# Performance work log

Hardware: AMD Instinct MI355X
Metric: run time of the kernel (lower is better)

The kernel has to match this reference:

```python
"""One inference step of a hybrid streaming encoder: YOCO-style dual path with S5 state-space layers (mixer A) followed by differential-attention layers (mixer B) that all read one shared K/V, Conformer macaron SwiGLU FFNs, DeepNorm post-LayerNorm, rotary positions and chunk-causal (CHUNK=64) masking.

Inputs:
  x_prompt      (BATCH, SEQ, D_MODEL)        first SEQ frames of BATCH new streams, positions 0..SEQ-1
  x_sample      (DEC_BATCH, DEC_SEQ, D_MODEL) next frames of DEC_BATCH running streams, positions PAST_LEN..PAST_LEN+DEC_SEQ-1
  cache_k       (DEC_BATCH, PAST_LEN, N_HEADS, 2, HEAD_DIM)  shared rotary keys (k1, k2) of the past frames
  cache_v       (DEC_BATCH, PAST_LEN, N_HEADS, V_DIM)        shared values of the past frames
  state_ssm_re  (N_A, DEC_BATCH, N_GROUPS, P_STATE)          real part of each S5 layer state
  state_ssm_im  (N_A, DEC_BATCH, N_GROUPS, P_STATE)          imaginary part of each S5 layer state
  followed by the weights.

Returns the tuple
  (y_prompt      (BATCH, SEQ, D_MODEL),
   y_sample      (DEC_BATCH, DEC_SEQ, D_MODEL),
   p_ssm_re      (N_A, BATCH, N_GROUPS, P_STATE)     final S5 states of the prompt streams,
   p_ssm_im      (N_A, BATCH, N_GROUPS, P_STATE),
   p_k           (BATCH, SEQ, N_HEADS, 2, HEAD_DIM)  shared K rows written by the prompt frames,
   p_v           (BATCH, SEQ, N_HEADS, V_DIM),
   s_ssm_re      (N_A, DEC_BATCH, N_GROUPS, P_STATE) updated S5 states of the sample streams,
   s_ssm_im      (N_A, DEC_BATCH, N_GROUPS, P_STATE),
   s_k           (DEC_BATCH, DEC_SEQ, N_HEADS, 2, HEAD_DIM) new shared K rows,
   s_v           (DEC_BATCH, DEC_SEQ, N_HEADS, V_DIM))
"""
import math
import jax
import jax.numpy as jnp
from jax import lax

D_MODEL = 1024
BATCH = 32
SEQ = 2048
DEPTH = 2
DEC_BATCH = 32
DEC_SEQ = 64
PAST_LEN = 4096

CHUNK = 64
N_A = DEPTH // 2
N_B = DEPTH - N_A
GROUP = 16
N_GROUPS = D_MODEL // GROUP
P_STATE = 64
HEAD_DIM = 64
V_DIM = 2 * HEAD_DIM
N_HEADS = D_MODEL // V_DIM
D_FF = ((8 * D_MODEL // 3 + 127) // 128) * 128
ROPE_THETA = 10000.0
Q_BLOCK = 128
ALPHA = (2 * DEPTH) ** 0.25
BETA = (8 * DEPTH) ** -0.25
LN_EPS = 1e-5
RMS_EPS = 1e-5


def layer_norm(x, g, b):
    xf = x.astype(jnp.float32)
    mu = jnp.mean(xf, axis=-1, keepdims=True)
    var = jnp.mean(jnp.square(xf - mu), axis=-1, keepdims=True)
    return ((xf - mu) * lax.rsqrt(var + LN_EPS) * g + b).astype(x.dtype)


def swiglu(x, w_in, w_out):
    a, gate = jnp.split(x @ w_in, 2, axis=-1)
    return (jax.nn.silu(a) * gate) @ w_out


def rope(x, pos):
    half = HEAD_DIM // 2
    inv = ROPE_THETA ** (-jnp.arange(half, dtype=jnp.float32) / half)
    ang = pos.astype(jnp.float32)[:, None] * inv[None, :]
    cos = jnp.cos(ang)[:, None, :]
    sin = jnp.sin(ang)[:, None, :]
    xf = x.astype(jnp.float32)
    x1, x2 = xf[..., :half], xf[..., half:]
    return jnp.concatenate([x1 * cos - x2 * sin, x1 * sin + x2 * cos], axis=-1).astype(x.dtype)


def s5_discretise(a_re, a_im, log_dt, b_re, b_im):
    f32 = jnp.float32
    lam_re = jnp.minimum(a_re.astype(f32), -1e-4)
    lam_im = a_im.astype(f32)
    dt = jnp.exp(log_dt.astype(f32))[:, None]
    mag = jnp.exp(lam_re * dt)
    lb_re = mag * jnp.cos(lam_im * dt)
    lb_im = mag * jnp.sin(lam_im * dt)
    den = lam_re * lam_re + lam_im * lam_im
    n_re = lb_re - 1.0
    c_re = (n_re * lam_re + lb_im * lam_im) / den
    c_im = (lb_im * lam_re - n_re * lam_im) / den
    b_re = b_re.astype(f32)
    b_im = b_im.astype(f32)
    bb_re = c_re[..., None] * b_re - c_im[..., None] * b_im
    bb_im = c_re[..., None] * b_im + c_im[..., None] * b_re
    return lb_re, lb_im, bb_re, bb_im


def complex_affine_combine(e1, e2):
    a1r, a1i, b1r, b1i = e1
    a2r, a2i, b2r, b2i = e2
    return (a2r * a1r - a2i * a1i,
            a2r * a1i + a2i * a1r,
            a2r * b1r - a2i * b1i + b2r,
            a2r * b1i + a2i * b1r + b2i)


def s5_mixer(x, h0_re, h0_im, a_re, a_im, log_dt, b_re, b_im, c_re, c_im, d_skip, w_glu):
    B, L, _ = x.shape
    f32 = jnp.float32
    lb_re, lb_im, bb_re, bb_im = s5_discretise(a_re, a_im, log_dt, b_re, b_im)
    c_re = c_re.astype(f32)
    c_im = c_im.astype(f32)
    blk = min(CHUNK, L)
    n_blk = L // blk
    u = x.astype(f32)
    u_blocks = u.reshape(B, n_blk, blk, N_GROUPS, GROUP).transpose(1, 0, 2, 3, 4)

    def block_step(carry, u_blk):
        h_re, h_im = carry
        bu_re = jnp.einsum('gpc,btgc->btgp', bb_re, u_blk)
        bu_im = jnp.einsum('gpc,btgc->btgp', bb_im, u_blk)
        bu_re = bu_re.at[:, 0].add(lb_re * h_re - lb_im * h_im)
        bu_im = bu_im.at[:, 0].add(lb_re * h_im + lb_im * h_re)
        a_r = jnp.broadcast_to(lb_re, bu_re.shape)
        a_i = jnp.broadcast_to(lb_im, bu_im.shape)
        _, _, hs_re, hs_im = lax.associative_scan(complex_affine_combine, (a_r, a_i, bu_re, bu_im), axis=1)
        y_blk = jnp.einsum('gcp,btgp->btgc', c_re, hs_re) - jnp.einsum('gcp,btgp->btgc', c_im, hs_im)
        return (hs_re[:, -1], hs_im[:, -1]), y_blk

    (h_re, h_im), y = lax.scan(block_step, (h0_re.astype(f32), h0_im.astype(f32)), u_blocks)
    y = y.transpose(1, 0, 2, 3, 4).reshape(B, L, D_MODEL) + d_skip.astype(f32) * u
    z = jax.nn.gelu(y).astype(x.dtype)
    out, gate = jnp.split(z @ w_glu, 2, axis=-1)
    return out * jax.nn.sigmoid(gate), h_re, h_im


def shared_kv(h, pos, w_kv):
    B, L, _ = h.shape
    k, v = jnp.split(h @ w_kv, 2, axis=-1)
    k = rope(k.reshape(B, L, 2 * N_HEADS, HEAD_DIM), pos).reshape(B, L, N_HEADS, 2, HEAD_DIM)
    return k, v.reshape(B, L, N_HEADS, V_DIM)


def diff_attend(q, q_pos, segments, lam):
    scale = HEAD_DIM ** -0.5
    scores = []
    for k, _, k_pos in segments:
        s = jnp.einsum('bqhmd,bkhmd->bhmqk', q, k).astype(jnp.float32) * scale
        visible = (k_pos[None, :] // CHUNK) <= (q_pos[:, None] // CHUNK)
        scores.append(jnp.where(visible, s, -1e30))
    p = jax.nn.softmax(jnp.concatenate(scores, axis=-1), axis=-1)
    p = p[:, :, 0] - lam * p[:, :, 1]
    out = 0.0
    start = 0
    for k, v, _ in segments:
        n = k.shape[1]
        out = out + jnp.einsum('bhqk,bkhe->bqhe', p[..., start:start + n].astype(v.dtype), v)
        start += n
    return out


def diff_attention(x, pos, k_sh, v_sh, k_past, v_past, pos_past, w_q, lam_vec, subln_g, w_o, layer_idx):
    B, L, _ = x.shape
    q = rope((x @ w_q).reshape(B, L, 2 * N_HEADS, HEAD_DIM), pos).reshape(B, L, N_HEADS, 2, HEAD_DIM)
    lam_init = 0.8 - 0.6 * math.exp(-0.3 * layer_idx)
    lv = lam_vec.astype(jnp.float32)
    lam = jnp.exp(jnp.sum(lv[0] * lv[1])) - jnp.exp(jnp.sum(lv[2] * lv[3])) + lam_init
    segments = [(k_sh, v_sh, pos)]
    if k_past is not None:
        segments = [(k_past, v_past, pos_past)] + segments
    if L <= Q_BLOCK:
        o = diff_attend(q, pos, segments, lam)
    else:
        n_qb = L // Q_BLOCK
        q_blocks = q.reshape(B, n_qb, Q_BLOCK, N_HEADS, 2, HEAD_DIM).transpose(1, 0, 2, 3, 4, 5)
        pos_blocks = pos.reshape(n_qb, Q_BLOCK)
        o = lax.map(lambda qp: diff_attend(qp[0], qp[1], segments, lam), (q_blocks, pos_blocks))
        o = o.transpose(1, 0, 2, 3, 4).reshape(B, L, N_HEADS, V_DIM)
    of = o.astype(jnp.float32)
    of = of * lax.rsqrt(jnp.mean(of * of, axis=-1, keepdims=True) + RMS_EPS) * subln_g * (1.0 - lam_init)
    return of.astype(x.dtype).reshape(B, L, D_MODEL) @ w_o


def run_trunk(x, pos, h0_re, h0_im, k_past, v_past, pos_past, w):
    new_re, new_im = [], []
    k_sh = v_sh = None
    for l in range(DEPTH):
        if l == N_A:
            k_sh, v_sh = shared_kv(x, pos, w['attn_w_kv'])
        g, b = w['ln_g'][l], w['ln_b'][l]
        x = layer_norm(ALPHA * x + 0.5 * swiglu(x, w['ffn_w_in'][l, 0], w['ffn_w_out'][l, 0]), g[0], b[0])
        if l < N_A:
            y, hr, hi = s5_mixer(x, h0_re[l], h0_im[l], w['ssm_a_re'][l], w['ssm_a_im'][l], w['ssm_log_dt'][l],
                                 w['ssm_b_re'][l], w['ssm_b_im'][l], w['ssm_c_re'][l], w['ssm_c_im'][l],
                                 w['ssm_d'][l], w['ssm_w_glu'][l])
            new_re.append(hr)
            new_im.append(hi)
        else:
            j = l - N_A
            y = diff_attention(x, pos, k_sh, v_sh, k_past, v_past, pos_past, w['attn_w_q'][j], w['attn_lam'][j],
                               w['attn_subln_g'][j], w['attn_w_o'][j], l)
        x = layer_norm(ALPHA * x + y, g[1], b[1])
        x = layer_norm(ALPHA * x + 0.5 * swiglu(x, w['ffn_w_in'][l, 1], w['ffn_w_out'][l, 1]), g[2], b[2])
    return x, jnp.stack(new_re), jnp.stack(new_im), k_sh, v_sh


def setup_inputs(seed: int = 0) -> dict:
    key = jax.random.key(seed)
    ks = jax.random.split(key, 24)
    f32 = jnp.float32

    def nrm(k, shape, s):
        return jax.random.normal(k, shape, f32) * s

    D = D_MODEL
    x_prompt = nrm(ks[0], (BATCH, SEQ, D), 1.0)
    x_sample = nrm(ks[1], (DEC_BATCH, DEC_SEQ, D), 1.0)
    cache_k = nrm(ks[2], (DEC_BATCH, PAST_LEN, N_HEADS, 2, HEAD_DIM), 1.0)
    cache_v = nrm(ks[3], (DEC_BATCH, PAST_LEN, N_HEADS, V_DIM), 1.0)
    state_ssm_re = nrm(ks[4], (N_A, DEC_BATCH, N_GROUPS, P_STATE), 0.1)
    state_ssm_im = nrm(ks[5], (N_A, DEC_BATCH, N_GROUPS, P_STATE), 0.1)
    ln_g = 1.0 + nrm(ks[6], (DEPTH, 3, D), 0.01)
    ln_b = nrm(ks[7], (DEPTH, 3, D), 0.01)
    ffn_w_in = nrm(ks[8], (DEPTH, 2, D, 2 * D_FF), D ** -0.5)
    ffn_w_out = nrm(ks[9], (DEPTH, 2, D_FF, D), (D_FF ** -0.5) * BETA)
    ssm_a_re = -0.5 + nrm(ks[10], (N_A, N_GROUPS, P_STATE), 0.01)
    ssm_a_im = math.pi * jnp.arange(P_STATE, dtype=f32) + nrm(ks[11], (N_A, N_GROUPS, P_STATE), 0.01)
    ssm_log_dt = jax.random.uniform(ks[12], (N_A, N_GROUPS), f32, math.log(1e-3), math.log(1e-1))
    ssm_b_re = nrm(ks[13], (N_A, N_GROUPS, P_STATE, GROUP), (2 * GROUP) ** -0.5)
    ssm_b_im = nrm(ks[14], (N_A, N_GROUPS, P_STATE, GROUP), (2 * GROUP) ** -0.5)
    ssm_c_re = nrm(ks[15], (N_A, N_GROUPS, GROUP, P_STATE), P_STATE ** -0.5)
    ssm_c_im = nrm(ks[16], (N_A, N_GROUPS, GROUP, P_STATE), P_STATE ** -0.5)
    ssm_d = nrm(ks[17], (N_A, D), 1.0)
    glu_scale = jnp.concatenate([jnp.full((D,), BETA, f32), jnp.ones((D,), f32)])
    ssm_w_glu = nrm(ks[18], (N_A, D, 2 * D), D ** -0.5) * glu_scale
    attn_w_q = nrm(ks[19], (N_B, D, D), D ** -0.5)
    kv_scale = jnp.concatenate([jnp.ones((D,), f32), jnp.full((D,), BETA, f32)])
    attn_w_kv = nrm(ks[20], (D, 2 * D), D ** -0.5) * kv_scale
    attn_lam = nrm(ks[21], (N_B, 4, HEAD_DIM), 0.1)
    attn_subln_g = 1.0 + nrm(ks[22], (N_B, V_DIM), 0.01)
    attn_w_o = nrm(ks[23], (N_B, D, D), (D ** -0.5) * BETA)
    return {'x_prompt': x_prompt, 'x_sample': x_sample, 'cache_k': cache_k, 'cache_v': cache_v,
            'state_ssm_re': state_ssm_re, 'state_ssm_im': state_ssm_im,
            'ln_g': ln_g, 'ln_b': ln_b, 'ffn_w_in': ffn_w_in, 'ffn_w_out': ffn_w_out,
            'ssm_a_re': ssm_a_re, 'ssm_a_im': ssm_a_im, 'ssm_log_dt': ssm_log_dt,
            'ssm_b_re': ssm_b_re, 'ssm_b_im': ssm_b_im, 'ssm_c_re': ssm_c_re, 'ssm_c_im': ssm_c_im,
            'ssm_d': ssm_d, 'ssm_w_glu': ssm_w_glu,
            'attn_w_q': attn_w_q, 'attn_w_kv': attn_w_kv, 'attn_lam': attn_lam,
            'attn_subln_g': attn_subln_g, 'attn_w_o': attn_w_o}


def reference(x_prompt, x_sample, cache_k, cache_v, state_ssm_re, state_ssm_im,
              ln_g, ln_b, ffn_w_in, ffn_w_out,
              ssm_a_re, ssm_a_im, ssm_log_dt, ssm_b_re, ssm_b_im, ssm_c_re, ssm_c_im, ssm_d, ssm_w_glu,
              attn_w_q, attn_w_kv, attn_lam, attn_subln_g, attn_w_o):
    w = {'ln_g': ln_g, 'ln_b': ln_b, 'ffn_w_in': ffn_w_in, 'ffn_w_out': ffn_w_out,
         'ssm_a_re': ssm_a_re, 'ssm_a_im': ssm_a_im, 'ssm_log_dt': ssm_log_dt,
         'ssm_b_re': ssm_b_re, 'ssm_b_im': ssm_b_im, 'ssm_c_re': ssm_c_re, 'ssm_c_im': ssm_c_im,
         'ssm_d': ssm_d, 'ssm_w_glu': ssm_w_glu,
         'attn_w_q': attn_w_q, 'attn_w_kv': attn_w_kv, 'attn_lam': attn_lam,
         'attn_subln_g': attn_subln_g, 'attn_w_o': attn_w_o}
    b_p, l_p, _ = x_prompt.shape
    pos_p = jnp.arange(l_p, dtype=jnp.int32)
    h0 = jnp.zeros((N_A, b_p, N_GROUPS, P_STATE), jnp.float32)
    y_prompt, p_ssm_re, p_ssm_im, p_k, p_v = run_trunk(x_prompt, pos_p, h0, h0, None, None, None, w)
    past = cache_k.shape[1]
    pos_past = jnp.arange(past, dtype=jnp.int32)
    pos_s = past + jnp.arange(x_sample.shape[1], dtype=jnp.int32)
    y_sample, s_ssm_re, s_ssm_im, s_k, s_v = run_trunk(x_sample, pos_s, state_ssm_re, state_ssm_im,
                                                       cache_k, cache_v, pos_past, w)
    return (y_prompt, y_sample, p_ssm_re, p_ssm_im, p_k, p_v, s_ssm_re, s_ssm_im, s_k, s_v)
```

## Files before the change

### kernel.hip

```cpp
#include <hip/hip_runtime.h>
#include <hip/hip_bf16.h>
#include <cstdio>
#include <cstdint>
#include <cmath>
#ifndef MK_ONE_LAUNCH
#define MK_ONE_LAUNCH 1
#endif
namespace pg8 {
#define PG8_LAS __attribute__((address_space(3)))
typedef unsigned short bf16_t;
typedef short bf16x8 __attribute__((ext_vector_type(8)));
typedef float f32x4 __attribute__((ext_vector_type(4)));
typedef unsigned u32x4 __attribute__((ext_vector_type(4)));
constexpr int BM = 256, BK = 64, HALF = 128, HTB = HALF * BK * 2  , STAGE_BYTES = 8 * HTB, NXCD = 8, WGM = 8;

__host__ __device__ __forceinline__ int lds_byte(int r, int c) { const int st = (r >> 4) * 2 + (c >> 5), rr = r & 15, cc = c & 31, ob = rr * 64 + cc * 2; return st * 1024 + (ob ^ (((ob >> 9) & 1) << 5)); }
__host__ __device__ __forceinline__ void stage_rc(int b, int& R, int& C) { const int st = b / 1024, sb = b % 1024, swz = sb ^ (((sb >> 9) & 1) << 5); R = (st >> 1) * 16 + swz / 64; C = (st & 1) * 32 + (swz % 64) / 2; }
__host__ __device__ __forceinline__ int perm32(int rho) { const int n = rho >> 4, i = rho & 15; return 8 * (i >> 2) + 4 * n + (i & 3); }

struct Unit { int pm, pn; };
struct Gemm { const bf16_t* A; const bf16_t* Bt; int M, N, K; };

struct StaticOrder {
    int nM, nN, nwg, G, c;
    __host__ __device__ void init(int M, int N, int G_, int c_) { nM = M / BM; nN = N / BM; nwg = nM * nN; G = G_; c = c_; }
    __host__ __device__ bool next(int i, Unit& u) const {
        const long L = (long)i * G + c; if (L >= nwg) return false;
        int wgid = (int)L; { const int q = nwg / NXCD, r = nwg % NXCD, xcd = wgid % NXCD, off = wgid / NXCD; wgid = (xcd < r ? xcd * (q + 1) : r * (q + 1) + (xcd - r) * q) + off; }
        const int nig = WGM * nN, gid = wgid / nig, fm = gid * WGM, gsz = (nM - fm) < WGM ? (nM - fm) : WGM;
        u.pm = fm + ((wgid % nig) % gsz); u.pn = (wgid % nig) / gsz; return true;
    }
    __device__ __forceinline__ void a_ready(const Unit&) const {}
    __device__ __forceinline__ void done(const Unit&) const {}
};

__device__ __forceinline__ unsigned cvt_pk_bf16(float lo, float hi) { unsigned r; asm volatile("v_cvt_pk_bf16_f32 %0, %1, %2" : "=v"(r) : "v"(lo), "v"(hi)); return r; }
typedef float f32x2 __attribute__((ext_vector_type(2)));
__device__ __forceinline__ float bf_lo(unsigned w) { return __uint_as_float(w << 16); }
__device__ __forceinline__ float bf_hi(unsigned w) { return __uint_as_float(w & 0xffff0000u); }
__device__ __forceinline__ float sigm(float a) { return __builtin_amdgcn_rcpf(1.f + __builtin_amdgcn_exp2f(-1.4426950408889634f * a)); }
constexpr float ALPHA_RES = 1.41421356237309515f;
#define PROBE_ATOM_OFF (5 * 2 * 67584)
constexpr float ST_S1 = 1048576.f, ST_S2 = 65536.f;
struct RowStat { float mean, rstd; };
__device__ __forceinline__ float ll2f(long long v) { return (float)(int)(v >> 32) * 4294967296.f + (float)(unsigned)v; }
__device__ __forceinline__ RowStat row_stat(const long long* st, int row) {
    typedef long long ll2 __attribute__((ext_vector_type(2)));
    const ll2 s = *(const ll2*)(st + 2 * (size_t)row);
    RowStat r; r.mean = ll2f(s.x) * (1.f / (ST_S1 * 1024.f)); const float ex2 = ll2f(s.y) * (1.f / (ST_S2 * 1024.f));
    r.rstd = __builtin_amdgcn_rsqf(ex2 - r.mean * r.mean + 1e-5f); return r;
}
__device__ __forceinline__ void stat_add(long long* st, int row, float ps, float pss, int fq) {
    ps += __shfl_xor(ps, 16); pss += __shfl_xor(pss, 16); ps += __shfl_xor(ps, 32); pss += __shfl_xor(pss, 32);
    if (fq == 0) {
        __hip_atomic_fetch_add(st + 2 * (size_t)row, (long long)(int)__builtin_rintf(ps * ST_S1), __ATOMIC_RELAXED, __HIP_MEMORY_SCOPE_AGENT);
        __hip_atomic_fetch_add(st + 2 * (size_t)row + 1, (long long)(int)__builtin_rintf(pss * ST_S2), __ATOMIC_RELAXED, __HIP_MEMORY_SCOPE_AGENT);
    }
#if defined(PROBE_ATOM2)
    if (fq == 0) {
        __hip_atomic_fetch_add(st + 2 * (size_t)row + PROBE_ATOM_OFF, (long long)(int)__builtin_rintf(ps * ST_S1), __ATOMIC_RELAXED, __HIP_MEMORY_SCOPE_AGENT);
        __hip_atomic_fetch_add(st + 2 * (size_t)row + 1 + PROBE_ATOM_OFF, (long long)(int)__builtin_rintf(pss * ST_S2), __ATOMIC_RELAXED, __HIP_MEMORY_SCOPE_AGENT);
    }
#endif
}
struct LnIn { const long long* st; const float* c1; const float* c2; };

template <bool LNIN> struct EpiSwiglu {
    static constexpr bool PERM = true, AFTER_DRAIN = false;
    bf16_t* H; int ldh; LnIn ln;
    __device__ __forceinline__ void operator()(const f32x4 (&acc)[2][2][4][2], const Unit& u, int wr, int wc, int fr, int fq) const {
        const int row0 = u.pm * BM + wr * 64 + fr, col0 = u.pn * HALF + wc * 32 + 8 * fq, pc0 = u.pn * BM + wc * 32 + 8 * fq;
        f32x4 c1a[2], c2a[2], c1g[2], c2g[2];
        if (LNIN) {
#pragma unroll
            for (int n = 0; n < 2; ++n) { c1a[n] = *(const f32x4*)(ln.c1 + pc0 + 4 * n); c2a[n] = *(const f32x4*)(ln.c2 + pc0 + 4 * n); c1g[n] = *(const f32x4*)(ln.c1 + pc0 + HALF + 4 * n); c2g[n] = *(const f32x4*)(ln.c2 + pc0 + HALF + 4 * n); }
        }
#pragma unroll
        for (int ai = 0; ai < 2; ++ai)
#pragma unroll
            for (int m = 0; m < 4; ++m) {
                const int row = row0 + ai * HALF + m * 16;
                RowStat rs{0.f, 1.f}; if (LNIN) rs = row_stat(ln.st, row);
                float h[8];
#pragma unroll
                for (int n = 0; n < 2; ++n)
#pragma unroll
                    for (int i = 0; i < 4; ++i) { float a = acc[ai][0][m][n][i], g = acc[ai][1][m][n][i];
                        if (LNIN) { a = rs.rstd * (a - rs.mean * c1a[n][i]) + c2a[n][i]; g = rs.rstd * (g - rs.mean * c1g[n][i]) + c2g[n][i]; }
                        h[4 * n + i] = a * sigm(a) * g; }
                u32x4 w; w.x = cvt_pk_bf16(h[0], h[1]); w.y = cvt_pk_bf16(h[2], h[3]); w.z = cvt_pk_bf16(h[4], h[5]); w.w = cvt_pk_bf16(h[6], h[7]);
                *(u32x4*)(H + (size_t)row * ldh + col0) = w;
            }
    }
};
struct LnRes { const long long* st; const float* g; const float* b; };
template <bool LNRES, bool STATS> struct EpiResid {
    static constexpr bool PERM = true, AFTER_DRAIN = false;
    const bf16_t* X; bf16_t* T; float s; LnRes lr; long long* st_out;
    __device__ __forceinline__ void operator()(const f32x4 (&acc)[2][2][4][2], const Unit& u, int wr, int wc, int fr, int fq) const {
        const int row0 = u.pm * BM + wr * 64 + fr, col0 = u.pn * BM + wc * 32 + 8 * fq;
        f32x4 gv[2][2], bv[2][2];
        if (LNRES) {
#pragma unroll
            for (int bj = 0; bj < 2; ++bj)
#pragma unroll
                for (int n = 0; n < 2; ++n) { gv[bj][n] = *(const f32x4*)(lr.g + col0 + bj * HALF + 4 * n); bv[bj][n] = *(const f32x4*)(lr.b + col0 + bj * HALF + 4 * n); }
        }
#pragma unroll
        for (int ai = 0; ai < 2; ++ai)
#pragma unroll
            for (int m = 0; m < 4; ++m) {
                const int row = row0 + ai * HALF + m * 16;
                RowStat rs{0.f, 1.f}; if (LNRES) rs = row_stat(lr.st, row);
                float ps = 0.f, pss = 0.f;
#pragma unroll
                for (int bj = 0; bj < 2; ++bj) {
                    const size_t off = (size_t)row * 1024 + col0 + bj * HALF;
                    const u32x4 xv = *(const u32x4*)(X + off);
                    float x[8] = {bf_lo(xv.x), bf_hi(xv.x), bf_lo(xv.y), bf_hi(xv.y), bf_lo(xv.z), bf_hi(xv.z), bf_lo(xv.w), bf_hi(xv.w)};
                    float t[8];
#pragma unroll
                    for (int n = 0; n < 2; ++n)
#pragma unroll
                        for (int i = 0; i < 4; ++i) { float xx = x[4 * n + i]; if (LNRES) xx = (xx - rs.mean) * rs.rstd * gv[bj][n][i] + bv[bj][n][i];
                            const float tt = ALPHA_RES * xx + s * acc[ai][bj][m][n][i]; t[4 * n + i] = tt; ps += tt; pss += tt * tt; }
                    u32x4 w; w.x = cvt_pk_bf16(t[0], t[1]); w.y = cvt_pk_bf16(t[2], t[3]); w.z = cvt_pk_bf16(t[4], t[5]); w.w = cvt_pk_bf16(t[6], t[7]);
                    *(u32x4*)(T + off) = w;
                }
                if (STATS) stat_add(st_out, row, ps, pss, fq);
            }
    }
};
struct EpiGlu {
    static constexpr bool PERM = true, AFTER_DRAIN = false;
    const bf16_t* X; bf16_t* T; LnRes lr; long long* st_out;
    __device__ __forceinline__ void operator()(const f32x4 (&acc)[2][2][4][2], const Unit& u, int wr, int wc, int fr, int fq) const {
        const int row0 = u.pm * BM + wr * 64 + fr, col0 = u.pn * HALF + wc * 32 + 8 * fq;
        f32x4 gv[2], bv[2];
#pragma unroll
        for (int n = 0; n < 2; ++n) { gv[n] = *(const f32x4*)(lr.g + col0 + 4 * n); bv[n] = *(const f32x4*)(lr.b + col0 + 4 * n); }
#pragma unroll
        for (int ai = 0; ai < 2; ++ai)
#pragma unroll
            for (int m = 0; m < 4; ++m) {
                const int row = row0 + ai * HALF + m * 16;
                const RowStat rs = row_stat(lr.st, row);
                const size_t off = (size_t)row * 1024 + col0;
                const u32x4 xv = *(const u32x4*)(X + off);
                float x[8] = {bf_lo(xv.x), bf_hi(xv.x), bf_lo(xv.y), bf_hi(xv.y), bf_lo(xv.z), bf_hi(xv.z), bf_lo(xv.w), bf_hi(xv.w)};
                float t[8], ps = 0.f, pss = 0.f;
#pragma unroll
                for (int n = 0; n < 2; ++n)
#pragma unroll
                    for (int i = 0; i < 4; ++i) { const float xx = (x[4 * n + i] - rs.mean) * rs.rstd * gv[n][i] + bv[n][i];
                        const float tt = ALPHA_RES * xx + acc[ai][0][m][n][i] * sigm(acc[ai][1][m][n][i]); t[4 * n + i] = tt; ps += tt; pss += tt * tt; }
                u32x4 w; w.x = cvt_pk_bf16(t[0], t[1]); w.y = cvt_pk_bf16(t[2], t[3]); w.z = cvt_pk_bf16(t[4], t[5]); w.w = cvt_pk_bf16(t[6], t[7]);
                *(u32x4*)(T + off) = w;
                stat_add(st_out, row, ps, pss, fq);
            }
    }
};
struct EpiQ {
    static constexpr bool PERM = true, AFTER_DRAIN = false;
    bf16_t* Q; const float* rc; const float* rs; float qscale; LnIn ln;
    __device__ __forceinline__ void operator()(const f32x4 (&acc)[2][2][4][2], const Unit& u, int wr, int wc, int fr, int fq) const {
        const int row0 = u.pm * BM + wr * 64 + fr, hh = 4 * u.pn + wc, pc0 = u.pn * BM + wc * 32 + 8 * fq;
        f32x4 c1a[2], c2a[2], c1g[2], c2g[2];
#pragma unroll
        for (int n = 0; n < 2; ++n) { c1a[n] = *(const f32x4*)(ln.c1 + pc0 + 4 * n); c2a[n] = *(const f32x4*)(ln.c2 + pc0 + 4 * n); c1g[n] = *(const f32x4*)(ln.c1 + pc0 + HALF + 4 * n); c2g[n] = *(const f32x4*)(ln.c2 + pc0 + HALF + 4 * n); }
#pragma unroll
        for (int ai = 0; ai < 2; ++ai)
#pragma unroll
            for (int m = 0; m < 4; ++m) {
                const int row = row0 + ai * HALF + m * 16;
                const int pos = row < 65536 ? (row & 2047) : 4096 + ((row - 65536) & 63);
                const RowStat st = row_stat(ln.st, row);
                float lo[8], hi[8];
#pragma unroll
                for (int n = 0; n < 2; ++n) {
                    const f32x4 c = *(const f32x4*)(rc + pos * 32 + 8 * fq + 4 * n), s = *(const f32x4*)(rs + pos * 32 + 8 * fq + 4 * n);
#pragma unroll
                    for (int i = 0; i < 4; ++i) { const float x1 = st.rstd * (acc[ai][0][m][n][i] - st.mean * c1a[n][i]) + c2a[n][i], x2 = st.rstd * (acc[ai][1][m][n][i] - st.mean * c1g[n][i]) + c2g[n][i];
                        lo[4 * n + i] = (x1 * c[i] - x2 * s[i]) * qscale; hi[4 * n + i] = (x1 * s[i] + x2 * c[i]) * qscale; }
                }
                bf16_t* dst = Q + (size_t)row * 1024 + 64 * hh + 8 * fq;
                u32x4 w; w.x = cvt_pk_bf16(lo[0], lo[1]); w.y = cvt_pk_bf16(lo[2], lo[3]); w.z = cvt_pk_bf16(lo[4], lo[5]); w.w = cvt_pk_bf16(lo[6], lo[7]);
                *(u32x4*)dst = w;
                w.x = cvt_pk_bf16(hi[0], hi[1]); w.y = cvt_pk_bf16(hi[2], hi[3]); w.z = cvt_pk_bf16(hi[4], hi[5]); w.w = cvt_pk_bf16(hi[6], hi[7]);
                *(u32x4*)(dst + 32) = w;
            }
    }
};
struct EpiKV {
    static constexpr bool PERM = true, AFTER_DRAIN = false;
    bf16_t *KBp, *VBp, *KCp, *VCp;
    float *pk, *pv, *sk, *sv;
    const float* rc; const float* rs; LnIn ln;
    __device__ __forceinline__ void operator()(const f32x4 (&acc)[2][2][4][2], const Unit& u, int wr, int wc, int fr, int fq) const {
        const int row0 = u.pm * BM + wr * 64 + fr, pc0 = u.pn * BM + wc * 32 + 8 * fq; const bool isk = u.pn < 4;
        f32x4 c1a[2], c2a[2], c1g[2], c2g[2];
#pragma unroll
        for (int n = 0; n < 2; ++n) { c1a[n] = *(const f32x4*)(ln.c1 + pc0 + 4 * n); c2a[n] = *(const f32x4*)(ln.c2 + pc0 + 4 * n); c1g[n] = *(const f32x4*)(ln.c1 + pc0 + HALF + 4 * n); c2g[n] = *(const f32x4*)(ln.c2 + pc0 + HALF + 4 * n); }
#pragma unroll
        for (int ai = 0; ai < 2; ++ai)
#pragma unroll
            for (int m = 0; m < 4; ++m) {
                const int row = row0 + ai * HALF + m * 16; const bool pr = row < 65536; const int rs_ = row - 65536;
                const int pos = pr ? (row & 2047) : 4096 + (rs_ & 63);
                const size_t brow = pr ? (size_t)row : (size_t)((rs_ >> 6) * 4160 + 4096 + (rs_ & 63));
                const size_t frow = pr ? (size_t)row : (size_t)rs_;
                const RowStat st = row_stat(ln.st, row);
                float v0[8], v1[8];
#pragma unroll
                for (int n = 0; n < 2; ++n)
#pragma unroll
                    for (int i = 0; i < 4; ++i) { v0[4 * n + i] = st.rstd * (acc[ai][0][m][n][i] - st.mean * c1a[n][i]) + c2a[n][i]; v1[4 * n + i] = st.rstd * (acc[ai][1][m][n][i] - st.mean * c1g[n][i]) + c2g[n][i]; }
                if (isk) {
                    const int hh = 4 * u.pn + wc;
                    float lo[8], hi[8];
#pragma unroll
                    for (int n = 0; n < 2; ++n) {
                        const f32x4 c = *(const f32x4*)(rc + pos * 32 + 8 * fq + 4 * n), s = *(const f32x4*)(rs + pos * 32 + 8 * fq + 4 * n);
#pragma unroll
                        for (int i = 0; i < 4; ++i) { lo[4 * n + i] = v0[4 * n + i] * c[i] - v1[4 * n + i] * s[i]; hi[4 * n + i] = v0[4 * n + i] * s[i] + v1[4 * n + i] * c[i]; }
                    }
                    bf16_t* dst = (pr ? KBp : KCp) + brow * 1024 + 64 * hh + 8 * fq;
                    u32x4 w; w.x = cvt_pk_bf16(lo[0], lo[1]); w.y = cvt_pk_bf16(lo[2], lo[3]); w.z = cvt_pk_bf16(lo[4], lo[5]); w.w = cvt_pk_bf16(lo[6], lo[7]);
                    *(u32x4*)dst = w;
                    w.x = cvt_pk_bf16(hi[0], hi[1]); w.y = cvt_pk_bf16(hi[2], hi[3]); w.z = cvt_pk_bf16(hi[4], hi[5]); w.w = cvt_pk_bf16(hi[6], hi[7]);
                    *(u32x4*)(dst + 32) = w;
                    float* fd = (pr ? pk : sk) + frow * 1024 + 64 * hh + 8 * fq;
                    *(f32x4*)fd = (f32x4){lo[0], lo[1], lo[2], lo[3]}; *(f32x4*)(fd + 4) = (f32x4){lo[4], lo[5], lo[6], lo[7]};
                    *(f32x4*)(fd + 32) = (f32x4){hi[0], hi[1], hi[2], hi[3]}; *(f32x4*)(fd + 36) = (f32x4){hi[4], hi[5], hi[6], hi[7]};
                } else {
                    const int col0 = (u.pn - 4) * BM + wc * 32 + 8 * fq;
                    u32x4 w; w.x = cvt_pk_bf16(v0[0], v0[1]); w.y = cvt_pk_bf16(v0[2], v0[3]); w.z = cvt_pk_bf16(v0[4], v0[5]); w.w = cvt_pk_bf16(v0[6], v0[7]);
                    *(u32x4*)((pr ? VBp : VCp) + brow * 1024 + col0) = w;
                    w.x = cvt_pk_bf16(v1[0], v1[1]); w.y = cvt_pk_bf16(v1[2], v1[3]); w.z = cvt_pk_bf16(v1[4], v1[5]); w.w = cvt_pk_bf16(v1[6], v1[7]);
                    *(u32x4*)((pr ? VBp : VCp) + brow * 1024 + col0 + HALF) = w;
                    float* fd = (pr ? pv : sv) + frow * 1024 + col0;
                    *(f32x4*)fd = (f32x4){v0[0], v0[1], v0[2], v0[3]}; *(f32x4*)(fd + 4) = (f32x4){v0[4], v0[5], v0[6], v0[7]};
                    *(f32x4*)(fd + HALF) = (f32x4){v1[0], v1[1], v1[2], v1[3]}; *(f32x4*)(fd + HALF + 4) = (f32x4){v1[4], v1[5], v1[6], v1[7]};
                }
            }
    }
};
template <class Epi, class Sched, bool ALIGN_EPI = false, bool SP2 = false>
__device__ __forceinline__ void gemm_phase(PG8_LAS unsigned char* lds, const Gemm g, const Sched& S, const Epi& E) {
    const int tid = threadIdx.x, wid = __builtin_amdgcn_readfirstlane(tid >> 6), lane = tid & 63, wr = wid >> 2, wc = wid & 3, fr = lane & 15, fq = lane >> 4;
    const int K = g.K, nt = K / BK;
    unsigned voffA[2], voffB[2];
#pragma unroll
    for (int i = 0; i < 2; ++i) { int R, C; stage_rc(tid * 16 + i * 8192, R, C); const int Rb = Epi::PERM ? ((R & ~31) + perm32(R & 31)) : R;
        voffA[i] = (unsigned)(R * K + C) * 2u; voffB[i] = (unsigned)(Rb * K + C) * 2u; }
    const size_t kstep = (size_t)(BK * 2);
    const size_t hstep = (size_t)HALF * K * 2;
    const size_t tstep = 2 * hstep;
    const unsigned ldsw = (unsigned)wid * 1024u;
    const int aoff = lds_byte(wr * 64 + fr, fq * 8), boff = lds_byte(wc * 32 + fr, fq * 8);
#define PG8_SA(b, h) (((b) * 2 + (h)) * HTB)
#define PG8_SB(b, h) ((4 + (b) * 2 + (h)) * HTB)
#define PG8_STAGE(bufoff, gbase, voff) do { _Pragma("unroll") for (int _i = 0; _i < 2; ++_i) \
        __builtin_amdgcn_global_load_lds((const unsigned*)((const char*)(gbase) + (voff)[_i]), (PG8_LAS unsigned*)(lds + (bufoff) + ldsw + _i * 8192), 16, 0, 0); } while (0)
#define PG8_LDA(dst, b, h) do { _Pragma("unroll") for (int m = 0; m < 4; ++m) _Pragma("unroll") for (int k = 0; k < 2; ++k) dst[m][k] = *(const PG8_LAS bf16x8*)(lds + PG8_SA(b, h) + aoff + m * 2048 + k * 1024); } while (0)
#define PG8_LDB(dst, b, h) do { _Pragma("unroll") for (int n = 0; n < 2; ++n) _Pragma("unroll") for (int k = 0; k < 2; ++k) dst[n][k] = *(const PG8_LAS bf16x8*)(lds + PG8_SB(b, h) + boff + n * 2048 + k * 1024); } while (0)
#define PG8_MMA(ai, bj, At, Bt) do { __builtin_amdgcn_s_setprio(1); _Pragma("unroll") for (int m = 0; m < 4; ++m) _Pragma("unroll") for (int n = 0; n < 2; ++n) _Pragma("unroll") for (int k = 0; k < 2; ++k) \
        acc[ai][bj][m][n] = __builtin_amdgcn_mfma_f32_16x16x32_bf16(Bt[n][k], At[m][k], acc[ai][bj][m][n], 0, 0, 0); __builtin_amdgcn_s_setprio(0); } while (0)
#define PG8_WAIT_V(n) asm volatile("s_waitcnt vmcnt(" #n ")" ::: "memory")
#define PG8_WAIT_L(n) asm volatile("s_waitcnt lgkmcnt(" #n ")" ::: "memory")
#define PG8_BAR __builtin_amdgcn_s_barrier()
#define PG8_SCHED __builtin_amdgcn_sched_barrier(0)
    Unit cur, nxt; int ui = 0;
    if (!S.next(0, cur)) return;
    f32x4 acc[2][2][4][2];
#pragma unroll
    for (int a = 0; a < 2; ++a)
#pragma unroll
        for (int b = 0; b < 2; ++b)
#pragma unroll
            for (int m = 0; m < 4; ++m)
#pragma unroll
                for (int n = 0; n < 2; ++n) acc[a][b][m][n] = (f32x4){0.f, 0.f, 0.f, 0.f};
    bf16x8 At[4][2], B0[2][2], B1[2][2];
    const char* cA = (const char*)g.A + (size_t)cur.pm * tstep; const char* cB = (const char*)g.Bt + (size_t)cur.pn * tstep;
    S.a_ready(cur);
    if constexpr (SP2) {
        PG8_STAGE(PG8_SB(0, 0), cB, voffB); PG8_STAGE(PG8_SB(0, 1), cB + hstep, voffB); PG8_STAGE(PG8_SA(0, 0), cA, voffA); PG8_STAGE(PG8_SA(0, 1), cA + hstep, voffA);
        if (wr == 1) PG8_BAR;
        PG8_WAIT_V(2); PG8_BAR;
        PG8_STAGE(PG8_SB(1, 0), cB + kstep, voffB); PG8_STAGE(PG8_SA(1, 0), cA + kstep, voffA); PG8_STAGE(PG8_SB(1, 1), cB + hstep + kstep, voffB);
        PG8_WAIT_V(6); PG8_BAR;
    } else {
        PG8_STAGE(PG8_SB(0, 0), cB, voffB); PG8_STAGE(PG8_SA(0, 0), cA, voffA); PG8_STAGE(PG8_SB(0, 1), cB + hstep, voffB); PG8_STAGE(PG8_SA(0, 1), cA + hstep, voffA);
        if (wr == 1) PG8_BAR;
        PG8_WAIT_V(4); PG8_BAR;
        PG8_STAGE(PG8_SB(1, 0), cB + kstep, voffB); PG8_STAGE(PG8_SA(1, 0), cA + kstep, voffA); PG8_STAGE(PG8_SB(1, 1), cB + hstep + kstep, voffB);
        PG8_WAIT_V(6); PG8_BAR;
    }
    for (;;) {
        const bool has_next = S.next(ui + 1, nxt);
        const char* nA = has_next ? (const char*)g.A + (size_t)nxt.pm * tstep : cA; const char* nB = has_next ? (const char*)g.Bt + (size_t)nxt.pn * tstep : cB;
        for (int t = 0; t < nt; t += 2) {
            const bool last = (t == nt - 2);
            const char* a1 = cA + (size_t)(t + 1) * kstep;
            const char* a2 = last ? nA : cA + (size_t)(t + 2) * kstep; const char* b2 = last ? nB : cB + (size_t)(t + 2) * kstep;
            const char* a3 = a2 + kstep; const char* b3 = b2 + kstep;
            if (last && has_next) S.a_ready(nxt);
            if constexpr (SP2) {
            PG8_LDB(B0, 0, 0); PG8_LDB(B1, 0, 1); PG8_SCHED; PG8_LDA(At, 0, 0); PG8_STAGE(PG8_SA(1, 1), a1 + hstep, voffA);
            PG8_WAIT_V(8); PG8_WAIT_L(0); PG8_BAR; PG8_MMA(0, 0, At, B0); PG8_MMA(0, 1, At, B1); PG8_BAR; PG8_SCHED;
            PG8_LDA(At, 0, 1); PG8_STAGE(PG8_SB(0, 0), b2, voffB); PG8_STAGE(PG8_SB(0, 1), b2 + hstep, voffB); PG8_STAGE(PG8_SA(0, 0), a2, voffA);
            PG8_WAIT_V(8); PG8_WAIT_L(0); PG8_BAR; PG8_MMA(1, 0, At, B0); PG8_MMA(1, 1, At, B1); PG8_BAR; PG8_SCHED;
            PG8_LDB(B0, 1, 0); PG8_LDB(B1, 1, 1); PG8_SCHED; PG8_LDA(At, 1, 0); PG8_STAGE(PG8_SA(0, 1), a2 + hstep, voffA);
            PG8_WAIT_V(8); PG8_WAIT_L(0); PG8_BAR; PG8_MMA(0, 0, At, B0); PG8_MMA(0, 1, At, B1); PG8_BAR; PG8_SCHED;
            PG8_LDA(At, 1, 1); PG8_STAGE(PG8_SB(1, 0), b3, voffB); PG8_STAGE(PG8_SB(1, 1), b3 + hstep, voffB); PG8_STAGE(PG8_SA(1, 0), a3, voffA);
            PG8_WAIT_V(8); PG8_WAIT_L(0); PG8_BAR; PG8_MMA(1, 0, At, B0); PG8_MMA(1, 1, At, B1); PG8_BAR; PG8_SCHED;
            } else {
            PG8_LDB(B0, 0, 0); PG8_SCHED; PG8_LDA(At, 0, 0); PG8_STAGE(PG8_SA(1, 1), a1 + hstep, voffA);
            PG8_WAIT_L(8); PG8_BAR; PG8_WAIT_L(0); PG8_MMA(0, 0, At, B0); PG8_BAR; PG8_SCHED;
            PG8_LDB(B1, 0, 1); PG8_STAGE(PG8_SB(0, 0), b2, voffB);
            PG8_BAR; PG8_WAIT_L(0); PG8_MMA(0, 1, At, B1); PG8_BAR;
            PG8_LDA(At, 0, 1); PG8_STAGE(PG8_SA(0, 0), a2, voffA);
            PG8_BAR; PG8_WAIT_L(0); PG8_MMA(1, 0, At, B0); PG8_BAR; PG8_SCHED;
            PG8_STAGE(PG8_SB(0, 1), b2 + hstep, voffB);
            PG8_WAIT_V(6); PG8_BAR; PG8_MMA(1, 1, At, B1); PG8_BAR;
            PG8_LDB(B0, 1, 0); PG8_SCHED; PG8_LDA(At, 1, 0); PG8_STAGE(PG8_SA(0, 1), a2 + hstep, voffA);
            PG8_WAIT_L(8); PG8_BAR; PG8_WAIT_L(0); PG8_MMA(0, 0, At, B0); PG8_BAR; PG8_SCHED;
            PG8_LDB(B1, 1, 1); PG8_STAGE(PG8_SB(1, 0), b3, voffB);
            PG8_BAR; PG8_WAIT_L(0); PG8_MMA(0, 1, At, B1); PG8_BAR;
            PG8_LDA(At, 1, 1); PG8_STAGE(PG8_SA(1, 0), a3, voffA);
            PG8_BAR; PG8_WAIT_L(0); PG8_MMA(1, 0, At, B0); PG8_BAR; PG8_SCHED;
            PG8_STAGE(PG8_SB(1, 1), b3 + hstep, voffB);
            PG8_WAIT_V(6); PG8_BAR; PG8_MMA(1, 1, At, B1); PG8_BAR;
            }
        }
        if constexpr (ALIGN_EPI) { if (wr == 0) PG8_BAR; }
        if constexpr (!Epi::AFTER_DRAIN) { E(acc, cur, wr, wc, fr, fq); S.done(cur); }
        if (!has_next) break;
#pragma unroll
        for (int a = 0; a < 2; ++a)
#pragma unroll
            for (int b = 0; b < 2; ++b)
#pragma unroll
                for (int m = 0; m < 4; ++m)
#pragma unroll
                    for (int n = 0; n < 2; ++n) acc[a][b][m][n] = (f32x4){0.f, 0.f, 0.f, 0.f};
        cur = nxt; cA = nA; cB = nB; ++ui;
        if constexpr (ALIGN_EPI) { if (wr == 1) PG8_BAR; }
    }
    PG8_WAIT_V(0);
    if constexpr (!ALIGN_EPI) { if (wr == 0) PG8_BAR; }
    PG8_BAR;
    if constexpr (Epi::AFTER_DRAIN) { E.fused(acc, cur, wr, wc, fr, fq, lds, wid, lane); S.done(cur); }
#undef PG8_SA
#undef PG8_SB
#undef PG8_STAGE
#undef PG8_LDA
#undef PG8_LDB
#undef PG8_MMA
#undef PG8_WAIT_V
#undef PG8_WAIT_L
#undef PG8_BAR
#undef PG8_SCHED
}
}
#ifndef PG8_SP2
#define PG8_SP2 true
#endif
namespace attn_body {
using bf16=__hip_bfloat16;
using bf16x8=__attribute__((ext_vector_type(8)))short;
using s16x4=__attribute__((ext_vector_type(4)))short;
using f32x16=__attribute__((ext_vector_type(16)))float;
using u32x4=__attribute__((ext_vector_type(4)))unsigned;
constexpr int D=64,DM=1024;
constexpr int NW=8,QBLK=32,KVBLK=64;
__device__ __forceinline__ int crow(int r,int hi){return (r&3)+8*(r>>2)+4*hi;}
#define SBAR() __builtin_amdgcn_sched_barrier(0)
constexpr int NSLOT=3, SLOTB=8192, RSLOT=2*SLOTB;
constexpr int LDS_K=0, LDS_V=NSLOT*RSLOT, LDS_WS=2*NSLOT*RSLOT, LDS_OST=LDS_WS+NW*64*4, LDS_BYTES=LDS_OST+NW*4096;
constexpr float C2=0.125f*1.4426950408889634f;
__device__ __forceinline__ void glds16(const void*gsrc,unsigned lds_dst){unsigned keep;
  asm volatile("s_mov_b32 %0, m0\n\ts_mov_b32 m0, %2\n\ts_nop 0\n\tglobal_load_lds_dwordx4 %1, off\n\ts_mov_b32 m0, %0":"=&s"(keep):"v"(gsrc),"s"(lds_dst):"memory");}
__device__ __forceinline__ void glds16s(const void*sbase,unsigned voff,unsigned lds_dst){unsigned keep;
  asm volatile("s_mov_b32 %0, m0\n\ts_mov_b32 m0, %3\n\ts_nop 4\n\tglobal_load_lds_dwordx4 %1, %2\n\ts_mov_b32 m0, %0":"=&s"(keep):"v"(voff),"s"(sbase),"s"(lds_dst):"memory");}
__device__ __forceinline__ const char* uni64(const void*p){ const unsigned long long v=(unsigned long long)p; const unsigned lo=__builtin_amdgcn_readfirstlane((unsigned)v),hi=__builtin_amdgcn_readfirstlane((unsigned)(v>>32)); return (const char*)(((unsigned long long)hi<<32)|lo); }
__device__ __forceinline__ float max3f(float a,float b,float c){float r;asm("v_max3_f32 %0, %1, %2, %3":"=v"(r):"v"(a),"v"(b),"v"(c));return r;}
__device__ __forceinline__ float max2f(float a,float b){float r;asm("v_max_f32_e32 %0, %1, %2":"=v"(r):"v"(a),"v"(b));return r;}
__device__ __forceinline__ float fadd_s(float a,float b){float r;asm("v_add_f32_e32 %0, %1, %2":"=v"(r):"v"(a),"v"(b));return r;}
__device__ __forceinline__ float fsub_s(float a,float b){float r;asm("v_sub_f32_e32 %0, %1, %2":"=v"(r):"v"(a),"v"(b));return r;}
typedef float f32x2_t __attribute__((ext_vector_type(2))); typedef __bf16 bf16x2_t __attribute__((ext_vector_type(2)));
__device__ __forceinline__ unsigned cvtpk_s(float lo,float hi){f32x2_t v={lo,hi};bf16x2_t b=__builtin_convertvector(v,bf16x2_t);return __builtin_bit_cast(unsigned,b);}
#define WAIT_BAR(N) asm volatile("s_waitcnt vmcnt(" #N ") lgkmcnt(0)\n\ts_barrier":::"memory")

__device__ __forceinline__ void qkt(f32x16&p0,f32x16&p1,const char*Kslot,const bf16x8*qr,const f32x16&negm,int r32,int hi){
  const char*kb=Kslot+hi*1024+r32*16;
  #pragma unroll
  for(int d0=0;d0<4;++d0){
    const bf16x8 b0=*reinterpret_cast<const bf16x8*>(kb+d0*2048);
    const bf16x8 b1=*reinterpret_cast<const bf16x8*>(kb+d0*2048+512);
    if(d0==0){p0=__builtin_amdgcn_mfma_f32_32x32x16_bf16(b0,qr[0],negm,0,0,0);p1=__builtin_amdgcn_mfma_f32_32x32x16_bf16(b1,qr[0],negm,0,0,0);}
    else{p0=__builtin_amdgcn_mfma_f32_32x32x16_bf16(b0,qr[d0],p0,0,0,0);p1=__builtin_amdgcn_mfma_f32_32x32x16_bf16(b1,qr[d0],p1,0,0,0);}}
}
typedef __attribute__((address_space(3))) const char* lds_cptr;
typedef short v4i16_t __attribute__((ext_vector_type(4)));
__device__ __forceinline__ void kload8(bf16x8*kf,lds_cptr kp){
  kf[0]=*(const __attribute__((address_space(3))) bf16x8*)(kp);      kf[1]=*(const __attribute__((address_space(3))) bf16x8*)(kp+512);
  kf[2]=*(const __attribute__((address_space(3))) bf16x8*)(kp+2048); kf[3]=*(const __attribute__((address_space(3))) bf16x8*)(kp+2560);
  kf[4]=*(const __attribute__((address_space(3))) bf16x8*)(kp+4096); kf[5]=*(const __attribute__((address_space(3))) bf16x8*)(kp+4608);
  kf[6]=*(const __attribute__((address_space(3))) bf16x8*)(kp+6144); kf[7]=*(const __attribute__((address_space(3))) bf16x8*)(kp+6656);
}
__device__ __forceinline__ void kload2(bf16x8*kf,lds_cptr kp,int j){ kf[2*j]=*(const __attribute__((address_space(3))) bf16x8*)(kp+j*2048); kf[2*j+1]=*(const __attribute__((address_space(3))) bf16x8*)(kp+j*2048+512); }
__device__ __forceinline__ s16x4 vtr(lds_cptr p){ return __builtin_bit_cast(s16x4,__builtin_amdgcn_ds_read_tr16_b64_v4i16((__attribute__((address_space(3))) v4i16_t*)p)); }
__device__ __forceinline__ float rowmax(const f32x16&p0,const f32x16&p1){
  float a=max3f(p0[0],p0[1],p1[0]),b=max3f(p0[2],p0[3],p1[1]);a=max3f(a,p1[2],p1[3]);
  #pragma unroll
  for(int r=4;r<16;r+=4){a=max3f(a,p0[r],p0[r+1]);b=max3f(b,p0[r+2],p0[r+3]);a=max3f(a,p1[r],p1[r+1]);b=max3f(b,p1[r+2],p1[r+3]);}
  const float m=max2f(a,b);
  auto rr=__builtin_amdgcn_permlane32_swap(__float_as_uint(m),__float_as_uint(m),false,false);
  return max2f(__uint_as_float(rr[0]),__uint_as_float(rr[1]));
}
__device__ __forceinline__ void pv(f32x16*o,int vb,bf16x8 pa0,bf16x8 pa1,bf16x8 pa2,bf16x8 pa3){
  #pragma unroll
  for(int d0=0;d0<2;++d0){s16x4 lo[4],hi[4];
    #pragma unroll
    for(int ks=0;ks<4;++ks){
      asm volatile("ds_read_b64_tr_b16 %0,%1 offset:%c2":"=&v"(lo[ks]):"v"(vb),"i"(d0*4096+ks*1024):"memory");
      asm volatile("ds_read_b64_tr_b16 %0,%1 offset:%c2":"=&v"(hi[ks]):"v"(vb),"i"(d0*4096+ks*1024+512):"memory");}
    asm volatile("s_waitcnt lgkmcnt(0)":::"memory");SBAR();
    #define PK(k) (bf16x8){lo[k][0],lo[k][1],lo[k][2],lo[k][3],hi[k][0],hi[k][1],hi[k][2],hi[k][3]}
    o[d0]=__builtin_amdgcn_mfma_f32_32x32x16_bf16(pa0,PK(0),o[d0],0,0,0);
    o[d0]=__builtin_amdgcn_mfma_f32_32x32x16_bf16(pa1,PK(1),o[d0],0,0,0);
    o[d0]=__builtin_amdgcn_mfma_f32_32x32x16_bf16(pa2,PK(2),o[d0],0,0,0);
    o[d0]=__builtin_amdgcn_mfma_f32_32x32x16_bf16(pa3,PK(3),o[d0],0,0,0);
    #undef PK
  }
}

#ifndef ATTN_STORE16
#define ATTN_STORE16(p,v) (*(u32x4*)(p)=(v))
#endif
template<int THRL> __device__ __forceinline__ void attn_unit(const bf16*Qw,const bf16*__restrict__ Kh,const bf16*__restrict__ Vh,bf16*Ow,int NTr,char*shm){
  const int tid=threadIdx.x,lane=tid&63,r32=lane&31,hi=lane>>5; const int wid=__builtin_amdgcn_readfirstlane(tid>>6);
  const int wm=wid>>2, wv=(wid>>1)&1;
  const unsigned lds0=(unsigned)(uintptr_t)shm;
  float*wsf=(float*)(shm+LDS_WS)+wid*64;
  const char*Kb=uni64(Kh); const char*Vb=uni64(Vh);
  const unsigned kvoff=(unsigned)((lane*DM+wid*8)*2);
  const unsigned vvoff=(unsigned)(((16*(wid&3)+(lane>>2))*DM+(wid>>2)*32+(lane&3)*8)*2);
  const unsigned kdst=lds0+LDS_K+wid*1024, vdst=lds0+LDS_V+wid*1024;
  const int NT=(NTr<=4)?4:((NTr+1)&~1); const int tmax=NTr-1;
  #define TCL(t) (((t)<tmax)?(t):tmax)
  #define DMA_K(t,slot) do{ const char*b_=Kb+(long)TCL(t)*(KVBLK*DM*2); glds16s(b_,kvoff,(unsigned)__builtin_amdgcn_readfirstlane(kdst+(slot))); glds16s(b_+128,kvoff,(unsigned)__builtin_amdgcn_readfirstlane(kdst+SLOTB+(slot))); }while(0)
  #define DMA_V(t,slot) do{ const char*b_=Vb+(long)TCL(t)*(KVBLK*DM*2); glds16s(b_,vvoff,(unsigned)__builtin_amdgcn_readfirstlane(vdst+(slot))); glds16s(b_+128,vvoff,(unsigned)__builtin_amdgcn_readfirstlane(vdst+SLOTB+(slot))); }while(0)
  const int vb0=(int)(lds0+LDS_V)+wv*SLOTB+((lane>>4)&1)*32+(lane&3)*8+(4*hi+((lane&15)>>2))*64;
  const char*Kbase=shm+LDS_K+wm*SLOTB; bf16x8 kf[8];
  const lds_cptr shm3=(lds_cptr)shm; const lds_cptr kp0=shm3+LDS_K+wm*SLOTB+hi*1024+r32*16; const lds_cptr vp0=shm3+LDS_V+wv*SLOTB+((lane>>4)&1)*32+(lane&3)*8+(4*hi+((lane&15)>>2))*64;
  DMA_K(0,0);DMA_V(0,0);DMA_K(1,RSLOT);
  bf16x8 qr[4];
  #pragma unroll
  for(int d0=0;d0<4;++d0)qr[d0]=*reinterpret_cast<const bf16x8*>(&Qw[(long)r32*DM+d0*16+hi*8]);
  float mhat=0.f,l_reg=0.f;f32x16 o[2];o[0]=f32x16{};o[1]=f32x16{};f32x16 negm; _Pragma("unroll") for(int r_=0;r_<16;++r_){ float z_; asm volatile("v_mov_b32 %0, 0":"=v"(z_)); negm[r_]=z_; }
  #define CMASK(P0,P1,t) do{ if((t)>=NTr){ _Pragma("unroll") for(int r_=0;r_<16;++r_){P0[r_]=-INFINITY;P1[r_]=-INFINITY;} } }while(0)
  bool resc=false;
  #define START(P0,P1) do{ const float rm=rowmax(P0,P1); resc=false; \
    { const float dl=rm; mhat=fadd_s(mhat,dl); \
      _Pragma("unroll") for(int r=0;r<16;++r){P0[r]=fsub_s(P0[r],dl);P1[r]=fsub_s(P1[r],dl);} \
      _Pragma("unroll") for(int r=0;r<16;++r)negm[r]=-mhat; asm volatile("":"+v"(negm)); } \
    _Pragma("unroll") for(int r=0;r<16;++r)P0[r]=__builtin_amdgcn_exp2f(P0[r]); }while(0)
  #define RESC() do{ if(resc){ asm volatile("s_waitcnt lgkmcnt(0)":::"memory"); \
      _Pragma("unroll") for(int d_=0;d_<2;++d_) _Pragma("unroll") for(int r=0;r<16;++r)o[d_][r]*=wsf[crow(r,hi)]; } }while(0)
  f32x16 pA0,pA1,pB0,pB1;
  int sl_prev=0,sl_cur=0,sl_next=RSLOT;
  #define ROT() do{sl_prev=sl_cur;sl_cur=sl_next;sl_next=(sl_next==(NSLOT-1)*RSLOT)?0:sl_next+RSLOT;}while(0)
  DMA_K(2,2*RSLOT);
  WAIT_BAR(6);
  qkt(pA0,pA1,Kbase,qr,negm,r32,hi);asm volatile("s_nop 15\n\ts_nop 7":"+v"(pA0),"+v"(pA1));
  START(pA0,pA1);
  _Pragma("unroll") for(int r=0;r<16;++r)pA1[r]=__builtin_amdgcn_exp2f(pA1[r]);
  WAIT_BAR(0);
  DMA_K(3,0);DMA_V(1,RSLOT);
  ROT();
  kload8(kf,kp0+sl_cur);
  WAIT_BAR(4);
  s16x4 vlo[8],vhi[8]; u32x4 pw0,pw1,pw2,pw3;
  #define PKW(P,B) cvtpk_s(P[B],P[B+1])
  #define PAF(k) __builtin_bit_cast(bf16x8,pw##k)
  #define VFR(i) (bf16x8){vlo[i][0],vlo[i][1],vlo[i][2],vlo[i][3],vhi[i][0],vhi[i][1],vhi[i][2],vhi[i][3]}
  #define PIN(x) asm volatile("":"+v"(x))
  #define MX3(a,b,c) __builtin_fmaxf(__builtin_fmaxf((a),(b)),(c))
  #define GAPA(MF,A0,A1,A2,A3,W0,W1,PW) do{ MF; sacc+=A0; sacc+=A1; sacc+=A2; sacc+=A3; PIN(sacc); W0; W1; PIN(PW); SBAR(); }while(0)
  #define EX(v) __builtin_amdgcn_exp2f(v)
  #define GAPB(MF,X,B) do{ MF; X[B]=EX(X[B]); X[B+1]=EX(X[B+1]); X[B+2]=EX(X[B+2]); X[B+3]=EX(X[B+3]); PIN(X); SBAR(); }while(0)
  #define VRD(i) do{ vlo[i]=vtr(vp_+(((i)>>2)*4096+((i)&3)*1024)); vhi[i]=vtr(vp_+(((i)>>2)*4096+((i)&3)*1024+512)); }while(0)
  #define KRD(G,j) do{ if(G){ kload2(kf,kp0+sl_next,j); SBAR(); } }while(0)
  #define STEP(C0,C1,P0,P1,t,GK,GV,GL) do{ SBAR(); \
    const lds_cptr vp_=vp0+sl_prev; \
    VRD(0); SBAR(); float sacc=(P0[0]+P0[1]); \
    GAPA(C0=__builtin_amdgcn_mfma_f32_32x32x16_bf16(kf[0],qr[0],negm,0,0,0), P0[2],P0[3],P0[4],P0[5],     pw0[0]=PKW(P0,0), pw0[1]=PKW(P0,2), pw0); \
    VRD(4); SBAR(); GAPA(C1=__builtin_amdgcn_mfma_f32_32x32x16_bf16(kf[1],qr[0],negm,0,0,0), P0[6],P0[7],P0[8],P0[9],     pw0[2]=PKW(P0,4), pw0[3]=PKW(P0,6), pw0); \
    VRD(1); SBAR(); GAPA(C0=__builtin_amdgcn_mfma_f32_32x32x16_bf16(kf[2],qr[1],C0,0,0,0),   P0[10],P0[11],P0[12],P0[13], pw1[0]=PKW(P0,8), pw1[1]=PKW(P0,10), pw1); \
    VRD(5); SBAR(); GAPA(C1=__builtin_amdgcn_mfma_f32_32x32x16_bf16(kf[3],qr[1],C1,0,0,0),   P0[14],P0[15],P1[0],P1[1],   pw1[2]=PKW(P0,12),pw1[3]=PKW(P0,14), pw1); \
    VRD(2); SBAR(); GAPA(C0=__builtin_amdgcn_mfma_f32_32x32x16_bf16(kf[4],qr[2],C0,0,0,0),   P1[2],P1[3],P1[4],P1[5],     pw2[0]=PKW(P1,0), pw2[1]=PKW(P1,2), pw2); \
    VRD(6); SBAR(); GAPA(C1=__builtin_amdgcn_mfma_f32_32x32x16_bf16(kf[5],qr[2],C1,0,0,0),   P1[6],P1[7],P1[8],P1[9],     pw2[2]=PKW(P1,4), pw2[3]=PKW(P1,6), pw2); \
    VRD(3); SBAR(); GAPA(C0=__builtin_amdgcn_mfma_f32_32x32x16_bf16(kf[6],qr[3],C0,0,0,0),   P1[10],P1[11],P1[12],P1[13], pw3[0]=PKW(P1,8), pw3[1]=PKW(P1,10), pw3); \
    VRD(7); SBAR(); GAPA(C1=__builtin_amdgcn_mfma_f32_32x32x16_bf16(kf[7],qr[3],C1,0,0,0),   P1[14],P1[15],0.f,0.f,       pw3[2]=PKW(P1,12),pw3[3]=PKW(P1,14), pw3); \
    l_reg+=sacc; \
    if(GK){DMA_K((t)+3,sl_cur);} if(GV){DMA_V((t)+1,sl_next);} \
    CMASK(C0,C1,t); \
    { float a=MX3(C0[0],C0[1],C1[0]),b=MX3(C0[2],C0[3],C1[1]); a=MX3(a,C1[2],C1[3]); \
      _Pragma("unroll") for(int r=4;r<16;r+=4){a=MX3(a,C0[r],C0[r+1]);b=MX3(b,C0[r+2],C0[r+3]);a=MX3(a,C1[r],C1[r+1]);b=MX3(b,C1[r+2],C1[r+3]);} \
      float rm=__builtin_fmaxf(a,b); { auto rr=__builtin_amdgcn_permlane32_swap(__float_as_uint(rm),__float_as_uint(rm),false,false); rm=__builtin_fmaxf(__uint_as_float(rr[0]),__uint_as_float(rr[1])); } \
      resc=false; \
      if(__builtin_expect(__any(rm>(float)THRL),0)){ const float dl=__builtin_fmaxf(rm,0.f); mhat+=dl; \
        _Pragma("unroll") for(int r=0;r<16;++r){C0[r]-=dl;C1[r]-=dl;} \
        _Pragma("unroll") for(int r=0;r<16;++r)negm[r]=-mhat; asm volatile("":"+v"(negm)); \
        const float f=__builtin_amdgcn_exp2f(-dl); l_reg*=f; if(hi==0)wsf[r32]=f; resc=true; } } \
    SBAR(); \
    GAPB(o[0]=__builtin_amdgcn_mfma_f32_32x32x16_bf16(PAF(0),VFR(0),o[0],0,0,0), C0,0); \
    GAPB(o[1]=__builtin_amdgcn_mfma_f32_32x32x16_bf16(PAF(0),VFR(4),o[1],0,0,0), C0,4); \
    KRD(GL,0); GAPB(o[0]=__builtin_amdgcn_mfma_f32_32x32x16_bf16(PAF(1),VFR(1),o[0],0,0,0), C0,8); \
    KRD(GL,1); GAPB(o[1]=__builtin_amdgcn_mfma_f32_32x32x16_bf16(PAF(1),VFR(5),o[1],0,0,0), C0,12); \
    KRD(GL,2); GAPB(o[0]=__builtin_amdgcn_mfma_f32_32x32x16_bf16(PAF(2),VFR(2),o[0],0,0,0), C1,0); \
    KRD(GL,3); GAPB(o[1]=__builtin_amdgcn_mfma_f32_32x32x16_bf16(PAF(2),VFR(6),o[1],0,0,0), C1,4); \
    GAPB(o[0]=__builtin_amdgcn_mfma_f32_32x32x16_bf16(PAF(3),VFR(3),o[0],0,0,0), C1,8); \
    GAPB(o[1]=__builtin_amdgcn_mfma_f32_32x32x16_bf16(PAF(3),VFR(7),o[1],0,0,0), C1,12); \
    }while(0)
  int t=1;
  #undef CMASK
  #define CMASK(P0,P1,t) do{}while(0)
  for(;t+5<NT;t+=2){
    STEP(pB0,pB1,pA0,pA1,t,true,true,true);     WAIT_BAR(4); RESC(); ROT();
    STEP(pA0,pA1,pB0,pB1,t+1,true,true,true);   WAIT_BAR(4); RESC(); ROT();
  }
  #undef CMASK
  #define CMASK(P0,P1,t) do{ if((t)>=NTr){ _Pragma("unroll") for(int r_=0;r_<16;++r_){P0[r_]=-INFINITY;P1[r_]=-INFINITY;} } }while(0)
  #define ENDW(tt) do{ if((tt)+3<NT){WAIT_BAR(4);} else if((tt)+2<NT){WAIT_BAR(2);} else {WAIT_BAR(0);} }while(0)
  for(;t+1<NT;t+=2){
    STEP(pB0,pB1,pA0,pA1,t,(t+3<NT),(t+1<NT),(t+1<NT));       ENDW(t);   RESC(); ROT();
    STEP(pA0,pA1,pB0,pB1,t+1,(t+4<NT),(t+2<NT),(t+2<NT));     ENDW(t+1); RESC(); ROT();
  }
  STEP(pB0,pB1,pA0,pA1,NT-1,false,false,false); RESC();
  { float sacc=pB0[0]+pB0[1]; _Pragma("unroll") for(int r=2;r<16;++r)sacc+=pB0[r]; _Pragma("unroll") for(int r=0;r<16;++r)sacc+=pB1[r]; l_reg+=sacc;
    pw0=(u32x4){PKW(pB0,0),PKW(pB0,2),PKW(pB0,4),PKW(pB0,6)};pw1=(u32x4){PKW(pB0,8),PKW(pB0,10),PKW(pB0,12),PKW(pB0,14)};pw2=(u32x4){PKW(pB1,0),PKW(pB1,2),PKW(pB1,4),PKW(pB1,6)};pw3=(u32x4){PKW(pB1,8),PKW(pB1,10),PKW(pB1,12),PKW(pB1,14)};
    SBAR(); pv(o,vb0+sl_cur,PAF(0),PAF(1),PAF(2),PAF(3)); }
  #undef PKW
  #undef PAF
  #undef VFR
  #undef PIN
  #undef MX3
  #undef GAPA
  #undef GAPB
  #undef EX
  #undef VRD
  #undef KRD
  #undef STEP
  #undef ENDW
  {auto rr=__builtin_amdgcn_permlane32_swap(__float_as_uint(l_reg),__float_as_uint(l_reg),false,false);l_reg=__uint_as_float(rr[0])+__uint_as_float(rr[1]);}
  if(hi==0)wsf[32+r32]=l_reg;asm volatile("s_waitcnt lgkmcnt(0)":::"memory");
  float rli[16];
  #pragma unroll
  for(int r=0;r<16;++r)rli[r]=__builtin_amdgcn_rcpf(wsf[32+crow(r,hi)]);
  { bf16*stg=(bf16*)(shm+LDS_OST)+wid*2048;
    #pragma unroll
    for(int r=0;r<16;++r){const int orow=crow(r,hi);
      #pragma unroll
      for(int d0=0;d0<2;++d0)stg[orow*64+d0*32+r32]=__float2bfloat16(o[d0][r]*rli[r]);}
    asm volatile("s_waitcnt lgkmcnt(0)":::"memory");
    #pragma unroll
    for(int i=0;i<4;++i){const int row=i*8+(lane>>3),ch=lane&7; const u32x4 v=*(const u32x4*)(stg+row*64+ch*8); ATTN_STORE16(Ow+(long)row*DM+ch*8,v);} }
  asm volatile("s_waitcnt lgkmcnt(0)\n\ts_barrier":::"memory");
  #undef DMA_K
  #undef DMA_V
  #undef TCL
  #undef CMASK
  #undef START
  #undef RESC
  #undef ROT
}
constexpr int ATTN_LDS_BYTES=LDS_BYTES;
#undef SBAR
#undef WAIT_BAR
}
constexpr int NWAVES = 8;
#ifndef MK_ONE_LAUNCH
#define MK_ONE_LAUNCH 1
#endif
constexpr int DMODEL = 1024, DFF = 2816, MP = 65536, MS = 2048, MT = MP + MS;
constexpr int NSTREAM_P = 32, SEQ_P = 2048, NSTREAM_S = 32, SEQ_S = 64, PAST = 4096, KCL = PAST + SEQ_S;
constexpr int NPHASE = 16;
constexpr float LN_EPSF = 1e-5f, RMS_EPSF = 1e-5f;
constexpr float LAM_INIT = 0.35550906759096924f;
constexpr size_t O_Y = 0, O_PSR = (size_t)MT * 1024, O_PSI = O_PSR + 131072, O_PK = O_PSI + 131072, O_PV = O_PK + (size_t)MP * 1024,
                 O_SSR = O_PV + (size_t)MP * 1024, O_SSI = O_SSR + 131072, O_SK = O_SSI + 131072, O_SV = O_SK + (size_t)MS * 1024, O_END = O_SV + (size_t)MS * 1024;
static_assert(O_END == 208142336ull, "output size");
constexpr size_t MiB = 1u << 20;
constexpr size_t WS_CTL = 0, CTL_ZERO_BYTES = 1 * MiB;
constexpr size_t WS_RC = 1 * MiB, WS_RS = 2 * MiB;
constexpr size_t WS_S5 = 3 * MiB;
constexpr size_t WS_WIN = 4 * MiB, WIN_BYTES = 11 * MiB;
constexpr size_t WS_WOUT = 48 * MiB, WOUT_BYTES = 5767168;
constexpr size_t WS_WGLU = 72 * MiB, WS_WQ = 76 * MiB, WS_WKV = 78 * MiB, WS_WO = 82 * MiB;
constexpr size_t WS_XB = 84 * MiB;
constexpr size_t WS_TB = WS_XB + 132 * MiB;
constexpr size_t WS_HB = WS_TB + 132 * MiB;
constexpr size_t WS_ZB = WS_HB, WS_QB = WS_HB, WS_O2 = WS_HB + 132 * MiB;
constexpr size_t WS_KB = WS_HB + 363 * MiB, WS_VB = WS_KB + 128 * MiB;
constexpr size_t WS_KC = WS_VB + 128 * MiB, WS_VC = WS_KC + 260 * MiB;
constexpr size_t WS_ST = WS_VC + 260 * MiB;
constexpr size_t WS_END = WS_ST + 12 * MiB;
constexpr size_t WS_C12LL = 65536;
constexpr size_t WS_C12F = WS_S5 + 640 * 1024;
constexpr int C_IN01 = 0, C_KV = 5632, C_IN10 = 7680, C_Q = 13312, C_IN11 = 14336, NC12 = 19968;
static_assert(WS_C12LL + 2 * NC12 * 8 <= CTL_ZERO_BYTES && (size_t)10 * MT * 16 <= 12 * MiB, "deferred LayerNorm tables");
static_assert(WS_WOUT + 4 * WOUT_BYTES <= WS_WGLU && WS_WIN + 4 * WIN_BYTES <= WS_WOUT, "weight map");
constexpr int CW_TMO = 0, CW_BAR = 4096;
constexpr int RING_BYTES = 133120;
constexpr int LDSCTL_OFF = 135168, MISC_OFF = LDSCTL_OFF + 320, LDS_BYTES = 147456;
static_assert(attn_body::ATTN_LDS_BYTES <= RING_BYTES && pg8::STAGE_BYTES <= RING_BYTES && MISC_OFF + 128 <= LDS_BYTES, "LDS map");

#define GAS __attribute__((address_space(1)))
#define LAS __attribute__((address_space(3)))
typedef unsigned short bf16;
typedef unsigned v4u __attribute__((ext_vector_type(4)));
typedef unsigned v2u __attribute__((ext_vector_type(2)));
typedef float f32x4 __attribute__((ext_vector_type(4)));
typedef GAS unsigned gu32;
#define RLX_AGENT __ATOMIC_RELAXED, __HIP_MEMORY_SCOPE_AGENT
#define LDS_WAIT() asm volatile("s_waitcnt lgkmcnt(0)" ::: "memory")
#define VM_WAIT() asm volatile("s_waitcnt vmcnt(0)" ::: "memory")
__device__ __forceinline__ unsigned f2bf(float f) { unsigned u = __builtin_bit_cast(unsigned, f); return (u + 0x7fffu + ((u >> 16) & 1u)) >> 16; }
__device__ __forceinline__ unsigned pk2(float lo, float hi) { return f2bf(lo) | (f2bf(hi) << 16); }
__device__ __forceinline__ float bflo(unsigned w) { return __uint_as_float(w << 16); }
__device__ __forceinline__ float bfhi(unsigned w) { return __uint_as_float(w & 0xffff0000u); }
__device__ __forceinline__ float wave_sum(float v) {
#pragma unroll
    for (int o = 1; o < 64; o <<= 1) v += __shfl_xor(v, o);
    return v;
}
#define XB_TMO      128
#define XB_XCNT(j)  (256  + 64 * (j))
#define XB_XSUB(j)  (1280 + 64 * (j))
#define XB_XGEN(j)  (2304 + 64 * (j))
#define XB_TOP      3328
#define XB_TOPGEN   3392
#define XCD_BAR_WORDS 3456
#define XB_SPIN_CAP (1u << 18)

__device__ __forceinline__ unsigned xb_ld(unsigned* p)              { return __hip_atomic_load(p, __ATOMIC_RELAXED, __HIP_MEMORY_SCOPE_AGENT); }
__device__ __forceinline__ unsigned xb_add(unsigned* p, unsigned v) { return __hip_atomic_fetch_add(p, v, __ATOMIC_RELAXED, __HIP_MEMORY_SCOPE_AGENT); }
__device__ __forceinline__ unsigned xb_xcc_id() { return (unsigned)__builtin_amdgcn_s_getreg((3 << 11) | 20) & 0xFu; }
#define XB_SPIN(cond, bar) do { unsigned _sp = 0; while (cond) { __builtin_amdgcn_s_sleep(1); \
    if ((++_sp & 255u) == 0u) { if (xb_ld(&(bar)[XB_TMO])) break; if (_sp > XB_SPIN_CAP) { atomicAdd(&(bar)[XB_TMO], 1u); break; } } } } while (0)

struct XcdBarrier {
    unsigned* bar; unsigned x;
    volatile LAS unsigned* st;
};

__device__ __forceinline__ XcdBarrier xcd_barrier_post(unsigned* bar, volatile LAS unsigned* st) {
    XcdBarrier b; b.bar = bar; b.x = xb_xcc_id(); b.st = st;
    if (threadIdx.x == 0) (void)xb_add(&bar[XB_XCNT(b.x)], 1u);
    return b;
}
__device__ __forceinline__ void xcd_barrier_complete(unsigned* bar, unsigned x, unsigned& nloc, unsigned& nx) {
    const unsigned G = gridDim.x * gridDim.y * gridDim.z;
    unsigned sum, cnt, mine, sp = 0u;
    for (;;) {
        sum = 0u; cnt = 0u; mine = 0u;
#pragma unroll
        for (unsigned j = 0; j < 16; ++j) { const unsigned c = xb_ld(&bar[XB_XCNT(j)]); sum += c; cnt += (c > 0u) ? 1u : 0u; mine = (j == x) ? c : mine; }
        if (sum == G) break;
        __builtin_amdgcn_s_sleep(1);
        if ((++sp & 255u) == 0u) { if (xb_ld(&bar[XB_TMO])) break; if (sp > XB_SPIN_CAP) { atomicAdd(&bar[XB_TMO], 1u); break; } }
    }
    nloc = mine > 0u ? mine : 1u; nx = cnt > 0u ? cnt : 1u;
}

__device__ __forceinline__ void xcd_barrier(const XcdBarrier& b) {
    asm volatile("s_waitcnt vmcnt(0)" ::: "memory");
    __syncthreads();
    if (threadIdx.x == 0) {
        unsigned* bar = b.bar;
        __builtin_amdgcn_s_waitcnt(0);
        unsigned nloc = b.st[0], nx = b.st[1];
        if (nloc == 0u) { xcd_barrier_complete(bar, b.x, nloc, nx); b.st[0] = nloc; b.st[1] = nx; }
        const unsigned old = xb_add(&bar[XB_XSUB(b.x)], 1u);
        const unsigned gen = old / nloc;
        if (old + 1u == (gen + 1u) * nloc) {
            __builtin_amdgcn_fence(__ATOMIC_RELEASE, "agent");
            asm volatile("s_waitcnt vmcnt(0)" ::: "memory");
            const unsigned og = xb_add(&bar[XB_TOP], 1u);
            const unsigned tg = og / nx;
            if (og + 1u == (tg + 1u) * nx) xb_add(&bar[XB_TOPGEN], 1u);
            else XB_SPIN(xb_ld(&bar[XB_TOPGEN]) == tg, bar);
            __builtin_amdgcn_fence(__ATOMIC_ACQUIRE, "agent");
            xb_add(&bar[XB_XGEN(b.x)], 1u);
            asm volatile("s_waitcnt vmcnt(0)" ::: "memory");
        } else {
            XB_SPIN(xb_ld(&bar[XB_XGEN(b.x)]) == gen, bar);
            __builtin_amdgcn_fence(__ATOMIC_ACQUIRE, "agent");
            asm volatile("s_waitcnt vmcnt(0)" ::: "memory");
        }
    }
    __syncthreads();
}
__device__ __forceinline__ void dsincos(double x, double& s, double& c) {
    const double k = __builtin_rint(x * 0.63661977236758134308);
    double r = __builtin_fma(-k, 1.57079632679489655800e+00, x); r = __builtin_fma(-k, 6.12323399573676603587e-17, r);
    const double z = r * r;
    double sp = 1.0 / 355687428096000.0;
    sp = __builtin_fma(sp, z, -1.0 / 1307674368000.0); sp = __builtin_fma(sp, z, 1.0 / 6227020800.0); sp = __builtin_fma(sp, z, -1.0 / 39916800.0); sp = __builtin_fma(sp, z, 1.0 / 362880.0);
    sp = __builtin_fma(sp, z, -1.0 / 5040.0); sp = __builtin_fma(sp, z, 1.0 / 120.0); sp = __builtin_fma(sp, z, -1.0 / 6.0); sp = __builtin_fma(sp, z, 1.0);
    const double sr = sp * r;
    double cp = -1.0 / 6402373705728000.0;
    cp = __builtin_fma(cp, z, 1.0 / 20922789888000.0); cp = __builtin_fma(cp, z, -1.0 / 87178291200.0); cp = __builtin_fma(cp, z, 1.0 / 479001600.0); cp = __builtin_fma(cp, z, -1.0 / 3628800.0);
    cp = __builtin_fma(cp, z, 1.0 / 40320.0); cp = __builtin_fma(cp, z, -1.0 / 720.0); cp = __builtin_fma(cp, z, 1.0 / 24.0); cp = __builtin_fma(cp, z, -0.5); cp = __builtin_fma(cp, z, 1.0);
    const int q = (int)((long long)k & 3);
    s = (q == 0) ? sr : (q == 1) ? cp : (q == 2) ? -sr : -cp;
    c = (q == 0) ? cp : (q == 1) ? -sr : (q == 2) ? -cp : sr;
}
__device__ __forceinline__ double dexp(double x) {
    const double n = __builtin_rint(x * 1.44269504088896338700e+00);
    double r = __builtin_fma(-n, 6.93147180369123816490e-01, x); r = __builtin_fma(-n, 1.90821492927058770002e-10, r);
    double p = 1.0 / 6227020800.0;
    p = __builtin_fma(p, r, 1.0 / 479001600.0); p = __builtin_fma(p, r, 1.0 / 39916800.0); p = __builtin_fma(p, r, 1.0 / 3628800.0); p = __builtin_fma(p, r, 1.0 / 362880.0); p = __builtin_fma(p, r, 1.0 / 40320.0);
    p = __builtin_fma(p, r, 1.0 / 5040.0); p = __builtin_fma(p, r, 1.0 / 720.0); p = __builtin_fma(p, r, 1.0 / 120.0); p = __builtin_fma(p, r, 1.0 / 24.0); p = __builtin_fma(p, r, 1.0 / 6.0);
    p = __builtin_fma(p, r, 0.5); p = __builtin_fma(p, r, 1.0); p = __builtin_fma(p, r, 1.0);
    const long long bits = ((long long)n + 1023ll) << 52;
    return p * __builtin_bit_cast(double, bits);
}

__device__ __forceinline__ int map_col(int mode, int j) {
    const int pn = j >> 8, bj = (j >> 7) & 1, jj = j & 127;
    if (mode == 1) return bj * 2816 + 128 * pn + jj;
    if (mode == 2) return bj * 1024 + 128 * pn + jj;
    if (mode == 3 || (mode == 4 && pn < 4)) return 64 * (4 * pn + (jj >> 5)) + 32 * bj + (jj & 31);
    return j;
}
__device__ __forceinline__ void p0_transpose_item(const float* W, int K, int ldw, int N, int mode, bf16* WT, LAS float* scr, int item, int lane, const float* gk, const float* bk, long long* c1, long long* c2) {
    const int nblk = N / 32, kb = item / nblk, nb = item % nblk, k0 = 64 * kb, n0 = 32 * nb, s0 = map_col(mode, n0);
    float p1 = 0.f, p2 = 0.f;
#pragma unroll 8
    for (int i = 0; i < 32; ++i) { const int kk = 2 * i + (lane >> 5); float v = W[(size_t)(k0 + kk) * ldw + s0 + (lane & 31)];
        if (gk) { p2 += v * bk[k0 + kk]; v *= gk[k0 + kk]; p1 += __uint_as_float(f2bf(v) << 16); }
        scr[kk * 33 + (lane & 31)] = v; }
    if (gk) { p1 += __shfl_xor(p1, 32); p2 += __shfl_xor(p2, 32);
        if (lane < 32) { __hip_atomic_fetch_add(c1 + n0 + lane, (long long)__builtin_rint((double)p1 * 4294967296.0), __ATOMIC_RELAXED, __HIP_MEMORY_SCOPE_AGENT);
                         __hip_atomic_fetch_add(c2 + n0 + lane, (long long)__builtin_rint((double)p2 * 4294967296.0), __ATOMIC_RELAXED, __HIP_MEMORY_SCOPE_AGENT); } }
    LDS_WAIT(); asm volatile("" ::: "memory");
    const int c = lane & 7;
#pragma unroll
    for (int j = 0; j < 4; ++j) { const int n = (lane >> 3) + 8 * j; const LAS float* s = scr + (8 * c) * 33 + n;
        v4u o; o.x = pk2(s[0 * 33], s[1 * 33]); o.y = pk2(s[2 * 33], s[3 * 33]); o.z = pk2(s[4 * 33], s[5 * 33]); o.w = pk2(s[6 * 33], s[7 * 33]);
        *(GAS v4u*)(WT + (size_t)(n0 + n) * K + k0 + 8 * c) = o; }
    LDS_WAIT(); asm volatile("" ::: "memory");
}
__device__ __forceinline__ void cvt_stream(const float* src, bf16* dst, size_t n8, size_t blk, size_t gap, size_t gt, size_t ngt) {
    for (size_t i = gt; i < n8; i += ngt) {
        const size_t e = i * 8; const f32x4 a = *(const GAS f32x4*)(src + e), b = *(const GAS f32x4*)(src + e + 4);
        v4u o; o.x = pk2(a.x, a.y); o.y = pk2(a.z, a.w); o.z = pk2(b.x, b.y); o.w = pk2(b.z, b.w);
        *(GAS v4u*)(dst + e + (gap ? (e / blk) * gap : 0)) = o;
    }
}
struct P0Args { const float *xp, *xs, *ck, *cv, *win, *wout, *wglu, *wq, *wkv, *wo, *a_re, *a_im, *log_dt, *b_re, *b_im, *ln_g, *ln_b; unsigned char* ws; };
__device__ __forceinline__ void p0_prologue(const P0Args& A, LAS unsigned char* lds, int vcu, int G, int wave, int lane) {
    LAS float* scr = (LAS float*)(lds + wave * 16384);
    const int gw = vcu * NWAVES + wave, NGW = G * NWAVES;
    unsigned char* ws = A.ws;
    constexpr int I_IN = 16 * 176, I_OUT = 44 * 32, I_GLU = 16 * 64, I_Q = 16 * 32, I_KV = 16 * 64, I_O = 16 * 32;
    constexpr int NITEMS = 4 * I_IN + 4 * I_OUT + I_GLU + I_Q + I_KV + I_O;
    long long* C1 = (long long*)(ws + WS_C12LL); long long* C2 = C1 + NC12;
    for (int it = gw; it < NITEMS; it += NGW) {
        int r = it;
        if (r < 4 * I_IN) { const int w = r / I_IN;
            const int lni = (w == 1) ? 1 : (w == 2) ? 2 : 4, co = (w == 1) ? C_IN01 : (w == 2) ? C_IN10 : C_IN11;
            p0_transpose_item(A.win + (size_t)w * 1024 * 5632, 1024, 5632, 5632, 1, (bf16*)(ws + WS_WIN + w * WIN_BYTES), scr, r % I_IN, lane, w ? A.ln_g + lni * 1024 : nullptr, A.ln_b + lni * 1024, C1 + co, C2 + co); continue; } r -= 4 * I_IN;
        if (r < 4 * I_OUT) { const int w = r / I_OUT; p0_transpose_item(A.wout + (size_t)w * 2816 * 1024, 2816, 1024, 1024, 0, (bf16*)(ws + WS_WOUT + w * WOUT_BYTES), scr, r % I_OUT, lane, nullptr, nullptr, nullptr, nullptr); continue; } r -= 4 * I_OUT;
        if (r < I_GLU) { p0_transpose_item(A.wglu, 1024, 2048, 2048, 2, (bf16*)(ws + WS_WGLU), scr, r, lane, nullptr, nullptr, nullptr, nullptr); continue; } r -= I_GLU;
        if (r < I_Q) { p0_transpose_item(A.wq, 1024, 1024, 1024, 3, (bf16*)(ws + WS_WQ), scr, r, lane, A.ln_g + 3 * 1024, A.ln_b + 3 * 1024, C1 + C_Q, C2 + C_Q); continue; } r -= I_Q;
        if (r < I_KV) { p0_transpose_item(A.wkv, 1024, 2048, 2048, 4, (bf16*)(ws + WS_WKV), scr, r, lane, A.ln_g + 2 * 1024, A.ln_b + 2 * 1024, C1 + C_KV, C2 + C_KV); continue; } r -= I_KV;
        p0_transpose_item(A.wo, 1024, 1024, 1024, 0, (bf16*)(ws + WS_WO), scr, r, lane, nullptr, nullptr, nullptr, nullptr);
    }
    const size_t gt = (size_t)gw * 64 + lane, ngt = (size_t)NGW * 64;
    for (size_t it = gt; it < (size_t)KCL * 32; it += ngt) {
        const int pos = (int)(it >> 5), i = (int)(it & 31);
        double th = 1.0; for (int k = 0; k < i; ++k) th *= 0.74989420933245582730;
        double s, c; dsincos((double)pos * th, s, c);
        ((float*)(ws + WS_RC))[it] = (float)c; ((float*)(ws + WS_RS))[it] = (float)s;
    }
    for (size_t it = gt; it < 4096; it += ngt) {
        const int g = (int)(it >> 6);
        const double lre = fmin((double)A.a_re[it], -1e-4), lim = (double)A.a_im[it], dt = dexp((double)A.log_dt[g]);
        const double mag = dexp(lre * dt); double sn, cs; dsincos(fabs(lim * dt), sn, cs); if (lim < 0.0) sn = -sn;
        const double lbr = mag * cs, lbi = mag * sn, den = lre * lre + lim * lim, nre = lbr - 1.0;
        const double cre = (nre * lre + lbi * lim) / den, cim = (lbi * lre - nre * lim) / den;
        float* lb = (float*)(ws + WS_S5); lb[2 * it] = (float)lbr; lb[2 * it + 1] = (float)lbi;
        float* bb = (float*)(ws + WS_S5) + 8192 + it * 32;
        for (int c = 0; c < 16; ++c) { const double br = A.b_re[it * 16 + c], bi = A.b_im[it * 16 + c]; bb[c] = (float)(cre * br - cim * bi); bb[16 + c] = (float)(cre * bi + cim * br); }
    }
    { v4u* stz = (v4u*)(ws + WS_ST); for (size_t it = gt; it < (size_t)10 * MT; it += ngt) stz[it] = (v4u){0u, 0u, 0u, 0u}; }
    cvt_stream(A.xp, (bf16*)(ws + WS_XB), (size_t)MP * 1024 / 8, 1, 0, gt, ngt);
    cvt_stream(A.xs, (bf16*)(ws + WS_XB) + (size_t)MP * 1024, (size_t)MS * 1024 / 8, 1, 0, gt, ngt);
    cvt_stream(A.ck, (bf16*)(ws + WS_KC), (size_t)NSTREAM_S * PAST * 1024 / 8, (size_t)PAST * 1024, (size_t)SEQ_S * 1024, gt, ngt);
    cvt_stream(A.cv, (bf16*)(ws + WS_VC), (size_t)NSTREAM_S * PAST * 1024 / 8, (size_t)PAST * 1024, (size_t)SEQ_S * 1024, gt, ngt);
}

__device__ __forceinline__ void ln_phase(const bf16* T, const float* g, const float* b, bf16* Xo, float* Yo, int gw, int NGW, int lane) {
    constexpr int RB = 4;
    float gv[16], bv[16];
#pragma unroll
    for (int j = 0; j < 2; ++j)
#pragma unroll
        for (int i = 0; i < 8; ++i) { gv[8 * j + i] = g[512 * j + 8 * lane + i]; bv[8 * j + i] = b[512 * j + 8 * lane + i]; }
    for (int rbase = gw * RB; rbase < MT; rbase += NGW * RB) {
        v4u t0[RB], t1[RB];
#pragma unroll
        for (int k = 0; k < RB; ++k) { const int row = (rbase + k < MT) ? rbase + k : MT - 1; const bf16* tp = T + (size_t)row * 1024 + 8 * lane; t0[k] = *(const GAS v4u*)tp; t1[k] = *(const GAS v4u*)(tp + 512); }
#pragma unroll
        for (int k = 0; k < RB; ++k) {
            const int row = rbase + k; if (row >= MT) break;
            float v[16];
            v[0] = bflo(t0[k].x); v[1] = bfhi(t0[k].x); v[2] = bflo(t0[k].y); v[3] = bfhi(t0[k].y); v[4] = bflo(t0[k].z); v[5] = bfhi(t0[k].z); v[6] = bflo(t0[k].w); v[7] = bfhi(t0[k].w);
            v[8] = bflo(t1[k].x); v[9] = bfhi(t1[k].x); v[10] = bflo(t1[k].y); v[11] = bfhi(t1[k].y); v[12] = bflo(t1[k].z); v[13] = bfhi(t1[k].z); v[14] = bflo(t1[k].w); v[15] = bfhi(t1[k].w);
            float s = 0.f;
#pragma unroll
            for (int i = 0; i < 16; ++i) s += v[i];
            const float mean = wave_sum(s) * (1.f / 1024.f); float s2 = 0.f;
#pragma unroll
            for (int i = 0; i < 16; ++i) { v[i] -= mean; s2 += v[i] * v[i]; }
            const float rstd = 1.f / sqrtf(wave_sum(s2) * (1.f / 1024.f) + LN_EPSF);
#pragma unroll
            for (int i = 0; i < 16; ++i) v[i] = v[i] * rstd * gv[i] + bv[i];
            if (Yo) {
                float* yp = Yo + (size_t)row * 1024 + 8 * lane;
                *(GAS f32x4*)yp = (f32x4){v[0], v[1], v[2], v[3]}; *(GAS f32x4*)(yp + 4) = (f32x4){v[4], v[5], v[6], v[7]};
                *(GAS f32x4*)(yp + 512) = (f32x4){v[8], v[9], v[10], v[11]}; *(GAS f32x4*)(yp + 516) = (f32x4){v[12], v[13], v[14], v[15]};
            } else {
                bf16* xp = Xo + (size_t)row * 1024 + 8 * lane;
                v4u o; o.x = pk2(v[0], v[1]); o.y = pk2(v[2], v[3]); o.z = pk2(v[4], v[5]); o.w = pk2(v[6], v[7]); *(GAS v4u*)xp = o;
                o.x = pk2(v[8], v[9]); o.y = pk2(v[10], v[11]); o.z = pk2(v[12], v[13]); o.w = pk2(v[14], v[15]); *(GAS v4u*)(xp + 512) = o;
            }
        }
    }
}

__device__ __forceinline__ void combine_phase(bf16* O1, const bf16* O2, const float* lamv, const float* subg, int gw, int NGW, int lane) {
    constexpr int RB = 4;
    const float lam = expf(wave_sum(lamv[lane] * lamv[64 + lane])) - expf(wave_sum(lamv[128 + lane] * lamv[192 + lane])) + LAM_INIT;
    float gs[16];
#pragma unroll
    for (int i = 0; i < 16; ++i) gs[i] = subg[(lane & 7) * 16 + i] * (1.f - LAM_INIT);
    for (int rbase = gw * RB; rbase < MT; rbase += NGW * RB) {
        v4u a0[RB], a1[RB], b0[RB], b1[RB];
#pragma unroll
        for (int k = 0; k < RB; ++k) { const int row = (rbase + k < MT) ? rbase + k : MT - 1; const bf16* p1 = O1 + (size_t)row * 1024 + 16 * lane; const bf16* p2 = O2 + (size_t)row * 1024 + 16 * lane;
            a0[k] = *(const GAS v4u*)p1; a1[k] = *(const GAS v4u*)(p1 + 8); b0[k] = *(const GAS v4u*)p2; b1[k] = *(const GAS v4u*)(p2 + 8); }
#pragma unroll
        for (int k = 0; k < RB; ++k) {
            const int row = rbase + k; if (row >= MT) break;
            float v[16];
            v[0] = bflo(a0[k].x) - lam * bflo(b0[k].x); v[1] = bfhi(a0[k].x) - lam * bfhi(b0[k].x); v[2] = bflo(a0[k].y) - lam * bflo(b0[k].y); v[3] = bfhi(a0[k].y) - lam * bfhi(b0[k].y);
            v[4] = bflo(a0[k].z) - lam * bflo(b0[k].z); v[5] = bfhi(a0[k].z) - lam * bfhi(b0[k].z); v[6] = bflo(a0[k].w) - lam * bflo(b0[k].w); v[7] = bfhi(a0[k].w) - lam * bfhi(b0[k].w);
            v[8] = bflo(a1[k].x) - lam * bflo(b1[k].x); v[9] = bfhi(a1[k].x) - lam * bfhi(b1[k].x); v[10] = bflo(a1[k].y) - lam * bflo(b1[k].y); v[11] = bfhi(a1[k].y) - lam * bfhi(b1[k].y);
            v[12] = bflo(a1[k].z) - lam * bflo(b1[k].z); v[13] = bfhi(a1[k].z) - lam * bfhi(b1[k].z); v[14] = bflo(a1[k].w) - lam * bflo(b1[k].w); v[15] = bfhi(a1[k].w) - lam * bfhi(b1[k].w);
            float ss = 0.f;
#pragma unroll
            for (int i = 0; i < 16; ++i) ss += v[i] * v[i];
            ss += __shfl_xor(ss, 1); ss += __shfl_xor(ss, 2); ss += __shfl_xor(ss, 4);
            const float r = 1.f / sqrtf(ss * (1.f / 128.f) + RMS_EPSF);
#pragma unroll
            for (int i = 0; i < 16; ++i) v[i] = v[i] * r * gs[i];
            bf16* p1 = O1 + (size_t)row * 1024 + 16 * lane;
            v4u o; o.x = pk2(v[0], v[1]); o.y = pk2(v[2], v[3]); o.z = pk2(v[4], v[5]); o.w = pk2(v[6], v[7]); *(GAS v4u*)p1 = o;
            o.x = pk2(v[8], v[9]); o.y = pk2(v[10], v[11]); o.z = pk2(v[12], v[13]); o.w = pk2(v[14], v[15]); *(GAS v4u*)(p1 + 8) = o;
        }
    }
}

__device__ __forceinline__ float gelu_tanh(float x) { const float t = 1.5957691216057308f * (x + 0.044715f * x * x * x); return x * __builtin_amdgcn_rcpf(1.f + __builtin_amdgcn_exp2f(-1.4426950408889634f * t)); }
struct S5Args { const bf16* XB; bf16* ZB; const float* s5p; const float *c_re, *c_im, *dsk, *st_re, *st_im; float* out; const long long* st; const float *lng, *lnb; };
typedef short s5_bf16x8 __attribute__((ext_vector_type(8)));
typedef float s5_f32x16 __attribute__((ext_vector_type(16)));
__device__ __forceinline__ int s5_crow(int r, int hi) { return (r & 3) + 8 * (r >> 2) + 4 * hi; }
constexpr int S5_RS = 272, S5_WAVE_LDS = 32 * S5_RS;
__device__ __forceinline__ void s5_mfma_phase(const S5Args& A, LAS unsigned char* hs, int gw, int NGW, int lane) {
    const int p32 = lane & 31, hi = lane >> 5;
    for (int pass = 0; pass < 2; ++pass)
    for (int wu = gw; wu < 2048; wu += NGW) {
        const int stream = wu >> 6, g = wu & 63, nsub = pass == 0 ? 64 : 2;
        const size_t row0 = pass == 0 ? (size_t)stream * 2048 : (size_t)MP + (size_t)stream * 64;
        s5_bf16x8 bre[2], bim[2]; float L[2][4][2]; float h[2][2];
#pragma unroll
        for (int pb = 0; pb < 2; ++pb) {
            const int gp = g * 64 + 32 * pb + p32; const float* bb = A.s5p + 8192 + gp * 32;
#pragma unroll
            for (int k = 0; k < 8; ++k) { const int c = 4 * hi + (k & 3) + 8 * (k >> 2); bre[pb][k] = (short)f2bf(bb[c]); bim[pb][k] = (short)f2bf(bb[16 + c]); }
            const float lr = A.s5p[2 * gp], li = A.s5p[2 * gp + 1];
            L[pb][0][0] = lr; L[pb][0][1] = li;
            L[pb][1][0] = lr * lr - li * li; L[pb][1][1] = 2.f * lr * li;
            L[pb][2][0] = L[pb][1][0] * lr - L[pb][1][1] * li; L[pb][2][1] = L[pb][1][0] * li + L[pb][1][1] * lr;
            L[pb][3][0] = L[pb][1][0] * L[pb][1][0] - L[pb][1][1] * L[pb][1][1]; L[pb][3][1] = 2.f * L[pb][1][0] * L[pb][1][1];
            h[pb][0] = 0.f; h[pb][1] = 0.f;
            if (pass == 1) { h[pb][0] = A.st_re[(stream * 64 + g) * 64 + 32 * pb + p32]; h[pb][1] = A.st_im[(stream * 64 + g) * 64 + 32 * pb + p32]; }
        }
        s5_bf16x8 cm[8];
#pragma unroll
        for (int kb = 0; kb < 8; ++kb)
#pragma unroll
            for (int k = 0; k < 8; ++k) { const int p = 8 * kb + 4 * hi + (k >> 1); const int ci = (g * 16 + (p32 & 15)) * 64 + p;
                const float v = (k & 1) ? -A.c_im[ci] : A.c_re[ci]; cm[kb][k] = (short)(p32 < 16 ? f2bf(v) : 0u); }
        float dk[8];
#pragma unroll
        for (int j = 0; j < 4; ++j) { dk[j] = A.dsk[g * 16 + 4 * hi + j]; dk[4 + j] = A.dsk[g * 16 + 8 + 4 * hi + j]; }
        float lg[8], lbv[8];
#pragma unroll
        for (int j = 0; j < 4; ++j) { lg[j] = A.lng[g * 16 + 4 * hi + j]; lg[4 + j] = A.lng[g * 16 + 8 + 4 * hi + j]; lbv[j] = A.lnb[g * 16 + 4 * hi + j]; lbv[4 + j] = A.lnb[g * 16 + 8 + 4 * hi + j]; }
        const bf16* up = A.XB + (row0 + p32) * 1024 + g * 16 + 4 * hi;
        const long long* sp = A.st + 2 * (row0 + p32);
        v2u u0 = *(const GAS v2u*)up, u1 = *(const GAS v2u*)(up + 8); long long s1 = sp[0], s2 = sp[1];
        LAS unsigned* hw = (LAS unsigned*)(hs + hi * 4 * S5_RS + 4 * p32);
        const LAS unsigned char* hr = hs + p32 * S5_RS + 16 * hi;
        for (int sc = 0; sc < nsub; ++sc) {
            v2u n0 = u0, n1 = u1; long long ns1 = s1, ns2 = s2;
            if (sc + 1 < nsub) { n0 = *(const GAS v2u*)(up + (size_t)(sc + 1) * 32768); n1 = *(const GAS v2u*)(up + (size_t)(sc + 1) * 32768 + 8); ns1 = sp[(size_t)(sc + 1) * 64]; ns2 = sp[(size_t)(sc + 1) * 64 + 1]; }
            {
                const float mean = pg8::ll2f(s1) * (1.f / (1048576.f * 1024.f)), ex2 = pg8::ll2f(s2) * (1.f / (65536.f * 1024.f)), rstd = __builtin_amdgcn_rsqf(ex2 - mean * mean + LN_EPSF);
                const float x0 = (bflo(u0.x) - mean) * rstd * lg[0] + lbv[0], x1 = (bfhi(u0.x) - mean) * rstd * lg[1] + lbv[1], x2 = (bflo(u0.y) - mean) * rstd * lg[2] + lbv[2], x3 = (bfhi(u0.y) - mean) * rstd * lg[3] + lbv[3];
                const float x4 = (bflo(u1.x) - mean) * rstd * lg[4] + lbv[4], x5 = (bfhi(u1.x) - mean) * rstd * lg[5] + lbv[5], x6 = (bflo(u1.y) - mean) * rstd * lg[6] + lbv[6], x7 = (bfhi(u1.y) - mean) * rstd * lg[7] + lbv[7];
                u0.x = pk2(x0, x1); u0.y = pk2(x2, x3); u1.x = pk2(x4, x5); u1.y = pk2(x6, x7);
            }
            const v4u uw = {u0.x, u0.y, u1.x, u1.y};
            const s5_bf16x8 ua = __builtin_bit_cast(s5_bf16x8, uw);
            s5_f32x16 xr[2], xi[2];
            const s5_f32x16 z16 = {};
#pragma unroll
            for (int pb = 0; pb < 2; ++pb) { xr[pb] = __builtin_amdgcn_mfma_f32_32x32x16_bf16(ua, bre[pb], z16, 0, 0, 0); xi[pb] = __builtin_amdgcn_mfma_f32_32x32x16_bf16(ua, bim[pb], z16, 0, 0, 0); }
#pragma unroll
            for (int pb = 0; pb < 2; ++pb) {
                const float l1r = L[pb][0][0], l1i = L[pb][0][1], l4r = L[pb][3][0], l4i = L[pb][3][1];
#pragma unroll
                for (int q = 0; q < 4; ++q)
#pragma unroll
                    for (int i = 1; i < 4; ++i) { const float pr = xr[pb][4 * q + i - 1], pi = xi[pb][4 * q + i - 1];
                        xr[pb][4 * q + i] += l1r * pr - l1i * pi; xi[pb][4 * q + i] += l1r * pi + l1i * pr; }
                float cr[9], ci[9]; cr[0] = h[pb][0]; ci[0] = h[pb][1];
#pragma unroll
                for (int q = 0; q < 4; ++q) {
                    const float er = xr[pb][4 * q + 3], ei = xi[pb][4 * q + 3];
                    const auto sr = __builtin_amdgcn_permlane32_swap(__float_as_uint(er), __float_as_uint(er), false, false);
                    const auto si = __builtin_amdgcn_permlane32_swap(__float_as_uint(ei), __float_as_uint(ei), false, false);
                    const float e0r = __uint_as_float(sr[0]), e1r = __uint_as_float(sr[1]), e0i = __uint_as_float(si[0]), e1i = __uint_as_float(si[1]);
                    cr[2 * q + 1] = l4r * cr[2 * q] - l4i * ci[2 * q] + e0r; ci[2 * q + 1] = l4r * ci[2 * q] + l4i * cr[2 * q] + e0i;
                    cr[2 * q + 2] = l4r * cr[2 * q + 1] - l4i * ci[2 * q + 1] + e1r; ci[2 * q + 2] = l4r * ci[2 * q + 1] + l4i * cr[2 * q + 1] + e1i;
                }
                h[pb][0] = cr[8]; h[pb][1] = ci[8];
#pragma unroll
                for (int q = 0; q < 4; ++q) { const float mr = hi ? cr[2 * q + 1] : cr[2 * q], mi = hi ? ci[2 * q + 1] : ci[2 * q];
#pragma unroll
                    for (int i = 0; i < 4; ++i) { xr[pb][4 * q + i] += L[pb][i][0] * mr - L[pb][i][1] * mi; xi[pb][4 * q + i] += L[pb][i][0] * mi + L[pb][i][1] * mr; } }
#pragma unroll
                for (int r = 0; r < 16; ++r) hw[((r & 3) + 8 * (r >> 2)) * (S5_RS / 4) + 32 * pb] = pk2(xr[pb][r], xi[pb][r]);
            }
            s5_f32x16 yt = {};
#pragma unroll
            for (int kb = 0; kb < 8; ++kb) { const s5_bf16x8 hf = *(const LAS s5_bf16x8*)(hr + 32 * kb); yt = __builtin_amdgcn_mfma_f32_32x32x16_bf16(cm[kb], hf, yt, 0, 0, 0); }
            {
                float z[8];
                z[0] = gelu_tanh(yt[0] + dk[0] * bflo(u0.x)); z[1] = gelu_tanh(yt[1] + dk[1] * bfhi(u0.x)); z[2] = gelu_tanh(yt[2] + dk[2] * bflo(u0.y)); z[3] = gelu_tanh(yt[3] + dk[3] * bfhi(u0.y));
                z[4] = gelu_tanh(yt[4] + dk[4] * bflo(u1.x)); z[5] = gelu_tanh(yt[5] + dk[5] * bfhi(u1.x)); z[6] = gelu_tanh(yt[6] + dk[6] * bflo(u1.y)); z[7] = gelu_tanh(yt[7] + dk[7] * bfhi(u1.y));
                bf16* zp = A.ZB + (row0 + (size_t)sc * 32 + p32) * 1024 + g * 16 + 4 * hi;
                v2u o; o.x = pk2(z[0], z[1]); o.y = pk2(z[2], z[3]); *(GAS v2u*)zp = o;
                o.x = pk2(z[4], z[5]); o.y = pk2(z[6], z[7]); *(GAS v2u*)(zp + 8) = o;
            }
            u0 = n0; u1 = n1; s1 = ns1; s2 = ns2;
        }
        if (hi == 0) {
            float* ore = A.out + (pass == 0 ? O_PSR : O_SSR) + (size_t)(stream * 64 + g) * 64 + p32;
            ore[0] = h[0][0]; ore[32] = h[1][0]; ore[131072] = h[0][1]; ore[131072 + 32] = h[1][1];
        }
    }
}
__device__ __forceinline__ void attention_phase(char* lds, const bf16* QB, const bf16* KB, const bf16* VB, const bf16* KC, const bf16* VC, bf16* O1, bf16* O2, int vcu, int G) {
    typedef attn_body::bf16 abf;
    const int wid = __builtin_amdgcn_readfirstlane((int)(threadIdx.x >> 6)), wm = wid >> 2, wv = (wid >> 1) & 1, qh = wid & 1;
    const int ngrp = G / 32;
    for (int grp = vcu / 32; grp < 8; grp += ngrp) {
        const int c = vcu % 32;
        for (int s = 0; s < 33; ++s) {
            const bool smp = (s == c); const int i = s - (s > c ? 1 : 0);
            const int bh = grp * 32 + (smp ? c : i), b = bh >> 3, h = bh & 7, j = (i & 1) ? 31 - c : c;
            const size_t qrow = smp ? (size_t)MP + (size_t)b * SEQ_S + 32 * qh : (size_t)b * SEQ_P + 64 * j + 32 * qh;
            const size_t krow = smp ? (size_t)b * KCL : (size_t)b * SEQ_P;
            const bf16* Kh = (smp ? KC : KB) + krow * 1024 + h * 128; const bf16* Vh = (smp ? VC : VB) + krow * 1024 + h * 128;
            attn_body::attn_unit<8>((const abf*)(QB + qrow * 1024 + h * 128 + wm * 64), (const abf*)Kh, (const abf*)Vh, (abf*)((wm ? O2 : O1) + qrow * 1024 + h * 128 + wv * 64), smp ? KCL / 64 : j + 1, lds);
        }
    }
}

struct Args { const float* in[24]; float* out; unsigned char* ws; int ph_lo, ph_hi, li, pad; };
__global__ void __launch_bounds__(NWAVES * 64, 2) yoco_fwd(Args args) {
    extern __shared__ __attribute__((aligned(16))) unsigned char lds[];
    LAS unsigned char* const L = (LAS unsigned char*)lds;
    volatile LAS unsigned* MISC = (volatile LAS unsigned*)(L + MISC_OFF);
    const int tid = threadIdx.x, lane = tid & 63, wave = __builtin_amdgcn_readfirstlane(tid >> 6);
    const int G = gridDim.x; const int bx = blockIdx.x; const int vcu = (G % 8 == 0) ? (bx % 8) * (G / 8) + bx / 8 : bx;
    const int gw = vcu * NWAVES + wave, NGW = G * NWAVES;
    unsigned char* ws = args.ws;
    gu32* ctl = (gu32*)(ws + WS_CTL);
    for (int u = tid; u < (LDS_BYTES - LDSCTL_OFF) / 4; u += NWAVES * 64) ((LAS unsigned*)(L + LDSCTL_OFF))[u] = 0u;
    __syncthreads();
    XcdBarrier bar; bar.bar = (unsigned*)(ctl + CW_BAR); bar.x = 0; bar.st = nullptr;
#if MK_ONE_LAUNCH
    bar = xcd_barrier_post((unsigned*)(ctl + CW_BAR), MISC + 8);
#endif
    const int lo = args.ph_lo, hi = args.ph_hi;
#ifndef PHMASK
#define PHMASK 0xffffffffu
#endif
#define IN(k) (((PHMASK >> (k)) & 1u) && lo <= (k) && (k) < hi)
#define SEAM(k) do { if (IN(k) && IN((k) + 1)) xcd_barrier(bar); } while (0)
    const float *x_prompt = args.in[0], *x_sample = args.in[1], *cache_k = args.in[2], *cache_v = args.in[3], *st_re = args.in[4], *st_im = args.in[5], *ln_g = args.in[6], *ln_b = args.in[7],
                *ffn_w_in = args.in[8], *ffn_w_out = args.in[9], *a_re = args.in[10], *a_im = args.in[11], *log_dt = args.in[12], *b_re = args.in[13], *b_im = args.in[14], *c_re = args.in[15],
                *c_im = args.in[16], *ssm_d = args.in[17], *w_glu = args.in[18], *w_q = args.in[19], *w_kv = args.in[20], *attn_lam = args.in[21], *subln_g = args.in[22], *w_o = args.in[23];
    float* out = args.out;
    bf16* XB = (bf16*)(ws + WS_XB); bf16* TB = (bf16*)(ws + WS_TB); bf16* HB = (bf16*)(ws + WS_HB); bf16* ZB = (bf16*)(ws + WS_ZB); bf16* QB = (bf16*)(ws + WS_QB); bf16* O2 = (bf16*)(ws + WS_O2);
    bf16* KB = (bf16*)(ws + WS_KB); bf16* VB = (bf16*)(ws + WS_VB); bf16* KC = (bf16*)(ws + WS_KC); bf16* VC = (bf16*)(ws + WS_VC);
    const float* RC = (const float*)(ws + WS_RC); const float* RS = (const float*)(ws + WS_RS);
#define WIN(i) ((const bf16*)(ws + WS_WIN + (size_t)(i) * WIN_BYTES))
#define WOUT(i) ((const bf16*)(ws + WS_WOUT + (size_t)(i) * WOUT_BYTES))
    long long* ST = (long long*)(ws + WS_ST);
#define STK(k) (ST + (size_t)(k) * 2 * MT)
    const float* C1F = (const float*)(ws + WS_C12F); const float* C2F = C1F + NC12;
#define LNIN(k, co) pg8::LnIn{STK(k), C1F + (co), C2F + (co)}
#define LNRES(k) pg8::LnRes{STK(k), ln_g + (k) * 1024, ln_b + (k) * 1024}
#define FFN_UP(i, Tin, LNF, lnin) do { pg8::Gemm g{Tin, WIN(i), MT, 2 * DFF, DMODEL}; pg8::StaticOrder S; S.init(MT, 2 * DFF, G, bx); pg8::EpiSwiglu<LNF> E{HB, DFF, lnin}; \
        pg8::gemm_phase<pg8::EpiSwiglu<LNF>, pg8::StaticOrder, true, true>(L, g, S, E); } while (0)
#define FFN_DOWN(i, Tin, Tout, LNR, lnres, STATS, stout) do { pg8::Gemm g{HB, WOUT(i), MT, DMODEL, DFF}; pg8::StaticOrder S; S.init(MT, DMODEL, G, bx); pg8::EpiResid<LNR, STATS> E{Tin, Tout, 0.5f, lnres, stout}; \
        pg8::gemm_phase<pg8::EpiResid<LNR, STATS>, pg8::StaticOrder, true, true>(L, g, S, E); } while (0)
    const pg8::LnIn noin{nullptr, nullptr, nullptr}; const pg8::LnRes nores{nullptr, nullptr, nullptr};

    if (IN(0)) { P0Args A{x_prompt, x_sample, cache_k, cache_v, ffn_w_in, ffn_w_out, w_glu, w_q, w_kv, w_o, a_re, a_im, log_dt, b_re, b_im, ln_g, ln_b, ws}; p0_prologue(A, L, vcu, G, wave, lane);
#if defined(PROBE_PRO2)
        __syncthreads(); p0_prologue(A, L, vcu, G, wave, lane);
#endif
    } SEAM(0);
    if (IN(1)) {
        {
            const long long* cl = (const long long*)(ws + WS_C12LL); float* cf = (float*)(ws + WS_C12F);
            for (int i = gw * 64 + lane; i < 2 * NC12; i += NGW * 64) cf[i] = (float)((double)cl[i] * (1.0 / 4294967296.0));
        }
        FFN_UP(0, XB, false, noin);
#if defined(PROBE_UP2)
        FFN_UP(0, XB, false, noin);
#endif
    } SEAM(1);
    if (IN(2)) { FFN_DOWN(0, XB, TB, false, nores, true, STK(0)); } SEAM(2);
    if (IN(3)) { S5Args A{TB, ZB, (const float*)(ws + WS_S5), c_re, c_im, ssm_d, st_re, st_im, out, STK(0), ln_g, ln_b};
                 s5_mfma_phase(A, L + wave * S5_WAVE_LDS, gw, NGW, lane);
#if defined(PROBE_S52)
                 s5_mfma_phase(A, L + wave * S5_WAVE_LDS, gw, NGW, lane);
#endif
    } SEAM(3);
    if (IN(4)) { pg8::Gemm g{ZB, (const bf16*)(ws + WS_WGLU), MT, 2048, DMODEL}; pg8::StaticOrder S; S.init(MT, 2048, G, bx); pg8::EpiGlu E{TB, XB, LNRES(0), STK(1)};
                 pg8::gemm_phase<pg8::EpiGlu, pg8::StaticOrder, true, true>(L, g, S, E); } SEAM(4);
    if (IN(5)) { FFN_UP(1, XB, true, LNIN(1, C_IN01));
#if defined(PROBE_UP2B)
        FFN_UP(1, XB, true, LNIN(1, C_IN01));
#endif
    } SEAM(5);
    if (IN(6)) { FFN_DOWN(1, XB, TB, true, LNRES(1), true, STK(2)); } SEAM(6);
    if (IN(7)) { { pg8::Gemm g{TB, (const bf16*)(ws + WS_WKV), MT, 2048, DMODEL}; pg8::StaticOrder S; S.init(MT, 2048, G, bx);
                   pg8::EpiKV E{KB, VB, KC, VC, out + O_PK, out + O_PV, out + O_SK, out + O_SV, RC, RS, LNIN(2, C_KV)};
                   pg8::gemm_phase<pg8::EpiKV, pg8::StaticOrder, true, true>(L, g, S, E); }
                 FFN_UP(2, TB, true, LNIN(2, C_IN10)); } SEAM(7);
    if (IN(8)) { FFN_DOWN(2, TB, XB, true, LNRES(2), true, STK(3)); } SEAM(8);
    if (IN(9)) { pg8::Gemm g{XB, (const bf16*)(ws + WS_WQ), MT, DMODEL, DMODEL}; pg8::StaticOrder S; S.init(MT, DMODEL, G, bx); pg8::EpiQ E{QB, RC, RS, attn_body::C2, LNIN(3, C_Q)};
                 pg8::gemm_phase<pg8::EpiQ, pg8::StaticOrder, true, true>(L, g, S, E); } SEAM(9);
    if (IN(10)) {
#if defined(PROBE_ATTN2)
        attention_phase((char*)lds, QB, KB, VB, KC, VC, TB, TB, vcu, G);
#endif
        attention_phase((char*)lds, QB, KB, VB, KC, VC, QB, O2, vcu, G); } SEAM(10);
    if (IN(11)) { combine_phase(QB, O2, attn_lam, subln_g, gw, NGW, lane); } SEAM(11);
    if (IN(12)) { pg8::Gemm g{QB, (const bf16*)(ws + WS_WO), MT, DMODEL, DMODEL}; pg8::StaticOrder S; S.init(MT, DMODEL, G, bx); pg8::EpiResid<true, true> E{XB, TB, 1.0f, LNRES(3), STK(4)};
                  pg8::gemm_phase<pg8::EpiResid<true, true>, pg8::StaticOrder, true, true>(L, g, S, E); } SEAM(12);
    if (IN(13)) { FFN_UP(3, TB, true, LNIN(4, C_IN11)); } SEAM(13);
    if (IN(14)) { FFN_DOWN(3, TB, XB, true, LNRES(4), false, (long long*)nullptr); } SEAM(14);
    if (IN(15)) { ln_phase(XB, ln_g + 5 * 1024, ln_b + 5 * 1024, nullptr, out + O_Y, gw, NGW, lane); }
#undef IN
#undef SEAM
}

extern "C" void kernel_launch(void* const* d_in, const int* in_sizes, int n_in, void* d_out, int out_size, void* d_ws, size_t ws_size, hipStream_t stream) {
    static int grid = 0;
    if (grid == 0) {
        if (n_in != 24 || (size_t)out_size != O_END || ws_size < WS_END) { fprintf(stderr, "kernel_launch: unexpected problem shape (n_in %d, out %d, ws %zu < %zu); nothing launched\n", n_in, out_size, ws_size, (size_t)WS_END); grid = -1; return; }
        int dev = 0, cus = 0, per_cu = 0;
        if (hipGetDevice(&dev) != hipSuccess || hipDeviceGetAttribute(&cus, hipDeviceAttributeMultiprocessorCount, dev) != hipSuccess) { grid = -1; return; }
        if (hipFuncSetAttribute((const void*)yoco_fwd, hipFuncAttributeMaxDynamicSharedMemorySize, LDS_BYTES) != hipSuccess) { fprintf(stderr, "kernel_launch: hipFuncSetAttribute failed\n"); grid = -1; return; }
        if (hipOccupancyMaxActiveBlocksPerMultiprocessor(&per_cu, (const void*)yoco_fwd, NWAVES * 64, LDS_BYTES) != hipSuccess || per_cu < 1) { fprintf(stderr, "kernel_launch: occupancy query reports %d blocks per CU\n", per_cu); }
        (void)hipGetLastError();
        grid = (cus / 32) * 32; if (grid < 32) grid = 32;
    }
    if (grid < 0) return;
    if (hipMemsetAsync((char*)d_ws + WS_CTL, 0, CTL_ZERO_BYTES, stream) != hipSuccess) return;
    Args a{};
    for (int i = 0; i < 24; ++i) a.in[i] = (const float*)d_in[i];
    a.out = (float*)d_out; a.ws = (unsigned char*)d_ws; a.pad = 0;
#if MK_ONE_LAUNCH
    a.ph_lo = 0; a.ph_hi = NPHASE; a.li = 0;
    hipLaunchKernelGGL(yoco_fwd, dim3(grid), dim3(NWAVES * 64), LDS_BYTES, stream, a);
#else
    for (int p = 0; p < NPHASE; ++p) { a.ph_lo = p; a.ph_hi = p + 1; a.li = p; hipLaunchKernelGGL(yoco_fwd, dim3(grid), dim3(NWAVES * 64), LDS_BYTES, stream, a); }
#endif
}
```

Before: 7.445 ms.

## Replace deferred LayerNorm epilogue fusion with explicit LayerNorm phases

Result: faster. 7.221 ms (-3.0%).

```diff
diff --git a/kernel.hip b/kernel.hip
--- a/kernel.hip
+++ b/kernel.hip
@@ -40,148 +40,87 @@
 __device__ __forceinline__ float bf_hi(unsigned w) { return __uint_as_float(w & 0xffff0000u); }
 __device__ __forceinline__ float sigm(float a) { return __builtin_amdgcn_rcpf(1.f + __builtin_amdgcn_exp2f(-1.4426950408889634f * a)); }
 constexpr float ALPHA_RES = 1.41421356237309515f;
-#define PROBE_ATOM_OFF (5 * 2 * 67584)
-constexpr float ST_S1 = 1048576.f, ST_S2 = 65536.f;
-struct RowStat { float mean, rstd; };
-__device__ __forceinline__ float ll2f(long long v) { return (float)(int)(v >> 32) * 4294967296.f + (float)(unsigned)v; }
-__device__ __forceinline__ RowStat row_stat(const long long* st, int row) {
-    typedef long long ll2 __attribute__((ext_vector_type(2)));
-    const ll2 s = *(const ll2*)(st + 2 * (size_t)row);
-    RowStat r; r.mean = ll2f(s.x) * (1.f / (ST_S1 * 1024.f)); const float ex2 = ll2f(s.y) * (1.f / (ST_S2 * 1024.f));
-    r.rstd = __builtin_amdgcn_rsqf(ex2 - r.mean * r.mean + 1e-5f); return r;
-}
-__device__ __forceinline__ void stat_add(long long* st, int row, float ps, float pss, int fq) {
-    ps += __shfl_xor(ps, 16); pss += __shfl_xor(pss, 16); ps += __shfl_xor(ps, 32); pss += __shfl_xor(pss, 32);
-    if (fq == 0) {
-        __hip_atomic_fetch_add(st + 2 * (size_t)row, (long long)(int)__builtin_rintf(ps * ST_S1), __ATOMIC_RELAXED, __HIP_MEMORY_SCOPE_AGENT);
-        __hip_atomic_fetch_add(st + 2 * (size_t)row + 1, (long long)(int)__builtin_rintf(pss * ST_S2), __ATOMIC_RELAXED, __HIP_MEMORY_SCOPE_AGENT);
-    }
-#if defined(PROBE_ATOM2)
-    if (fq == 0) {
-        __hip_atomic_fetch_add(st + 2 * (size_t)row + PROBE_ATOM_OFF, (long long)(int)__builtin_rintf(ps * ST_S1), __ATOMIC_RELAXED, __HIP_MEMORY_SCOPE_AGENT);
-        __hip_atomic_fetch_add(st + 2 * (size_t)row + 1 + PROBE_ATOM_OFF, (long long)(int)__builtin_rintf(pss * ST_S2), __ATOMIC_RELAXED, __HIP_MEMORY_SCOPE_AGENT);
-    }
-#endif
-}
-struct LnIn { const long long* st; const float* c1; const float* c2; };
-
-template <bool LNIN> struct EpiSwiglu {
+
+struct EpiSwiglu {
     static constexpr bool PERM = true, AFTER_DRAIN = false;
-    bf16_t* H; int ldh; LnIn ln;
+    bf16_t* H; int ldh;
     __device__ __forceinline__ void operator()(const f32x4 (&acc)[2][2][4][2], const Unit& u, int wr, int wc, int fr, int fq) const {
-        const int row0 = u.pm * BM + wr * 64 + fr, col0 = u.pn * HALF + wc * 32 + 8 * fq, pc0 = u.pn * BM + wc * 32 + 8 * fq;
-        f32x4 c1a[2], c2a[2], c1g[2], c2g[2];
-        if (LNIN) {
-#pragma unroll
-            for (int n = 0; n < 2; ++n) { c1a[n] = *(const f32x4*)(ln.c1 + pc0 + 4 * n); c2a[n] = *(const f32x4*)(ln.c2 + pc0 + 4 * n); c1g[n] = *(const f32x4*)(ln.c1 + pc0 + HALF + 4 * n); c2g[n] = *(const f32x4*)(ln.c2 + pc0 + HALF + 4 * n); }
-        }
+        const int row0 = u.pm * BM + wr * 64 + fr, col0 = u.pn * HALF + wc * 32 + 8 * fq;
 #pragma unroll
         for (int ai = 0; ai < 2; ++ai)
 #pragma unroll
             for (int m = 0; m < 4; ++m) {
-                const int row = row0 + ai * HALF + m * 16;
-                RowStat rs{0.f, 1.f}; if (LNIN) rs = row_stat(ln.st, row);
                 float h[8];
 #pragma unroll
                 for (int n = 0; n < 2; ++n)
 #pragma unroll
-                    for (int i = 0; i < 4; ++i) { float a = acc[ai][0][m][n][i], g = acc[ai][1][m][n][i];
-                        if (LNIN) { a = rs.rstd * (a - rs.mean * c1a[n][i]) + c2a[n][i]; g = rs.rstd * (g - rs.mean * c1g[n][i]) + c2g[n][i]; }
-                        h[4 * n + i] = a * sigm(a) * g; }
+                    for (int i = 0; i < 4; ++i) { const float a = acc[ai][0][m][n][i], g = acc[ai][1][m][n][i]; h[4 * n + i] = a * sigm(a) * g; }
                 u32x4 w; w.x = cvt_pk_bf16(h[0], h[1]); w.y = cvt_pk_bf16(h[2], h[3]); w.z = cvt_pk_bf16(h[4], h[5]); w.w = cvt_pk_bf16(h[6], h[7]);
-                *(u32x4*)(H + (size_t)row * ldh + col0) = w;
+                *(u32x4*)(H + (size_t)(row0 + ai * HALF + m * 16) * ldh + col0) = w;
             }
     }
 };
-struct LnRes { const long long* st; const float* g; const float* b; };
-template <bool LNRES, bool STATS> struct EpiResid {
+struct EpiResid {
     static constexpr bool PERM = true, AFTER_DRAIN = false;
-    const bf16_t* X; bf16_t* T; float s; LnRes lr; long long* st_out;
+    const bf16_t* X; bf16_t* T; float s;
     __device__ __forceinline__ void operator()(const f32x4 (&acc)[2][2][4][2], const Unit& u, int wr, int wc, int fr, int fq) const {
         const int row0 = u.pm * BM + wr * 64 + fr, col0 = u.pn * BM + wc * 32 + 8 * fq;
-        f32x4 gv[2][2], bv[2][2];
-        if (LNRES) {
-#pragma unroll
-            for (int bj = 0; bj < 2; ++bj)
-#pragma unroll
-                for (int n = 0; n < 2; ++n) { gv[bj][n] = *(const f32x4*)(lr.g + col0 + bj * HALF + 4 * n); bv[bj][n] = *(const f32x4*)(lr.b + col0 + bj * HALF + 4 * n); }
-        }
 #pragma unroll
         for (int ai = 0; ai < 2; ++ai)
 #pragma unroll
-            for (int m = 0; m < 4; ++m) {
-                const int row = row0 + ai * HALF + m * 16;
-                RowStat rs{0.f, 1.f}; if (LNRES) rs = row_stat(lr.st, row);
-                float ps = 0.f, pss = 0.f;
+            for (int m = 0; m < 4; ++m)
 #pragma unroll
                 for (int bj = 0; bj < 2; ++bj) {
-                    const size_t off = (size_t)row * 1024 + col0 + bj * HALF;
-                    const u32x4 xv = *(const u32x4*)(X + off);
-                    float x[8] = {bf_lo(xv.x), bf_hi(xv.x), bf_lo(xv.y), bf_hi(xv.y), bf_lo(xv.z), bf_hi(xv.z), bf_lo(xv.w), bf_hi(xv.w)};
-                    float t[8];
-#pragma unroll
-                    for (int n = 0; n < 2; ++n)
-#pragma unroll
-                        for (int i = 0; i < 4; ++i) { float xx = x[4 * n + i]; if (LNRES) xx = (xx - rs.mean) * rs.rstd * gv[bj][n][i] + bv[bj][n][i];
-                            const float tt = ALPHA_RES * xx + s * acc[ai][bj][m][n][i]; t[4 * n + i] = tt; ps += tt; pss += tt * tt; }
-                    u32x4 w; w.x = cvt_pk_bf16(t[0], t[1]); w.y = cvt_pk_bf16(t[2], t[3]); w.z = cvt_pk_bf16(t[4], t[5]); w.w = cvt_pk_bf16(t[6], t[7]);
+                    const size_t off = (size_t)(row0 + ai * HALF + m * 16) * 1024 + col0 + bj * HALF;
+                    const u32x4 xv = *(const u32x4*)(X + off); const f32x4 a0 = acc[ai][bj][m][0], a1 = acc[ai][bj][m][1];
+                    u32x4 w;
+                    w.x = cvt_pk_bf16(ALPHA_RES * bf_lo(xv.x) + s * a0[0], ALPHA_RES * bf_hi(xv.x) + s * a0[1]);
+                    w.y = cvt_pk_bf16(ALPHA_RES * bf_lo(xv.y) + s * a0[2], ALPHA_RES * bf_hi(xv.y) + s * a0[3]);
+                    w.z = cvt_pk_bf16(ALPHA_RES * bf_lo(xv.z) + s * a1[0], ALPHA_RES * bf_hi(xv.z) + s * a1[1]);
+                    w.w = cvt_pk_bf16(ALPHA_RES * bf_lo(xv.w) + s * a1[2], ALPHA_RES * bf_hi(xv.w) + s * a1[3]);
                     *(u32x4*)(T + off) = w;
                 }
-                if (STATS) stat_add(st_out, row, ps, pss, fq);
-            }
     }
 };
 struct EpiGlu {
     static constexpr bool PERM = true, AFTER_DRAIN = false;
-    const bf16_t* X; bf16_t* T; LnRes lr; long long* st_out;
+    const bf16_t* X; bf16_t* T;
     __device__ __forceinline__ void operator()(const f32x4 (&acc)[2][2][4][2], const Unit& u, int wr, int wc, int fr, int fq) const {
         const int row0 = u.pm * BM + wr * 64 + fr, col0 = u.pn * HALF + wc * 32 + 8 * fq;
-        f32x4 gv[2], bv[2];
-#pragma unroll
-        for (int n = 0; n < 2; ++n) { gv[n] = *(const f32x4*)(lr.g + col0 + 4 * n); bv[n] = *(const f32x4*)(lr.b + col0 + 4 * n); }
 #pragma unroll
         for (int ai = 0; ai < 2; ++ai)
 #pragma unroll
             for (int m = 0; m < 4; ++m) {
-                const int row = row0 + ai * HALF + m * 16;
-                const RowStat rs = row_stat(lr.st, row);
-                const size_t off = (size_t)row * 1024 + col0;
+                const size_t off = (size_t)(row0 + ai * HALF + m * 16) * 1024 + col0;
                 const u32x4 xv = *(const u32x4*)(X + off);
-                float x[8] = {bf_lo(xv.x), bf_hi(xv.x), bf_lo(xv.y), bf_hi(xv.y), bf_lo(xv.z), bf_hi(xv.z), bf_lo(xv.w), bf_hi(xv.w)};
-                float t[8], ps = 0.f, pss = 0.f;
-#pragma unroll
-                for (int n = 0; n < 2; ++n)
-#pragma unroll
-                    for (int i = 0; i < 4; ++i) { const float xx = (x[4 * n + i] - rs.mean) * rs.rstd * gv[n][i] + bv[n][i];
-                        const float tt = ALPHA_RES * xx + acc[ai][0][m][n][i] * sigm(acc[ai][1][m][n][i]); t[4 * n + i] = tt; ps += tt; pss += tt * tt; }
-                u32x4 w; w.x = cvt_pk_bf16(t[0], t[1]); w.y = cvt_pk_bf16(t[2], t[3]); w.z = cvt_pk_bf16(t[4], t[5]); w.w = cvt_pk_bf16(t[6], t[7]);
+                const f32x4 o0 = acc[ai][0][m][0], o1 = acc[ai][0][m][1], g0 = acc[ai][1][m][0], g1 = acc[ai][1][m][1];
+                u32x4 w;
+                w.x = cvt_pk_bf16(ALPHA_RES * bf_lo(xv.x) + o0[0] * sigm(g0[0]), ALPHA_RES * bf_hi(xv.x) + o0[1] * sigm(g0[1]));
+                w.y = cvt_pk_bf16(ALPHA_RES * bf_lo(xv.y) + o0[2] * sigm(g0[2]), ALPHA_RES * bf_hi(xv.y) + o0[3] * sigm(g0[3]));
+                w.z = cvt_pk_bf16(ALPHA_RES * bf_lo(xv.z) + o1[0] * sigm(g1[0]), ALPHA_RES * bf_hi(xv.z) + o1[1] * sigm(g1[1]));
+                w.w = cvt_pk_bf16(ALPHA_RES * bf_lo(xv.w) + o1[2] * sigm(g1[2]), ALPHA_RES * bf_hi(xv.w) + o1[3] * sigm(g1[3]));
                 *(u32x4*)(T + off) = w;
-                stat_add(st_out, row, ps, pss, fq);
             }
     }
 };
 struct EpiQ {
     static constexpr bool PERM = true, AFTER_DRAIN = false;
-    bf16_t* Q; const float* rc; const float* rs; float qscale; LnIn ln;
+    bf16_t* Q; const float* rc; const float* rs; float qscale;
     __device__ __forceinline__ void operator()(const f32x4 (&acc)[2][2][4][2], const Unit& u, int wr, int wc, int fr, int fq) const {
-        const int row0 = u.pm * BM + wr * 64 + fr, hh = 4 * u.pn + wc, pc0 = u.pn * BM + wc * 32 + 8 * fq;
-        f32x4 c1a[2], c2a[2], c1g[2], c2g[2];
-#pragma unroll
-        for (int n = 0; n < 2; ++n) { c1a[n] = *(const f32x4*)(ln.c1 + pc0 + 4 * n); c2a[n] = *(const f32x4*)(ln.c2 + pc0 + 4 * n); c1g[n] = *(const f32x4*)(ln.c1 + pc0 + HALF + 4 * n); c2g[n] = *(const f32x4*)(ln.c2 + pc0 + HALF + 4 * n); }
+        const int row0 = u.pm * BM + wr * 64 + fr, hh = 4 * u.pn + wc;
 #pragma unroll
         for (int ai = 0; ai < 2; ++ai)
 #pragma unroll
             for (int m = 0; m < 4; ++m) {
                 const int row = row0 + ai * HALF + m * 16;
                 const int pos = row < 65536 ? (row & 2047) : 4096 + ((row - 65536) & 63);
-                const RowStat st = row_stat(ln.st, row);
                 float lo[8], hi[8];
 #pragma unroll
                 for (int n = 0; n < 2; ++n) {
                     const f32x4 c = *(const f32x4*)(rc + pos * 32 + 8 * fq + 4 * n), s = *(const f32x4*)(rs + pos * 32 + 8 * fq + 4 * n);
-#pragma unroll
-                    for (int i = 0; i < 4; ++i) { const float x1 = st.rstd * (acc[ai][0][m][n][i] - st.mean * c1a[n][i]) + c2a[n][i], x2 = st.rstd * (acc[ai][1][m][n][i] - st.mean * c1g[n][i]) + c2g[n][i];
-                        lo[4 * n + i] = (x1 * c[i] - x2 * s[i]) * qscale; hi[4 * n + i] = (x1 * s[i] + x2 * c[i]) * qscale; }
+                    const f32x4 x1 = acc[ai][0][m][n], x2 = acc[ai][1][m][n];
+#pragma unroll
+                    for (int i = 0; i < 4; ++i) { lo[4 * n + i] = (x1[i] * c[i] - x2[i] * s[i]) * qscale; hi[4 * n + i] = (x1[i] * s[i] + x2[i] * c[i]) * qscale; }
                 }
                 bf16_t* dst = Q + (size_t)row * 1024 + 64 * hh + 8 * fq;
                 u32x4 w; w.x = cvt_pk_bf16(lo[0], lo[1]); w.y = cvt_pk_bf16(lo[2], lo[3]); w.z = cvt_pk_bf16(lo[4], lo[5]); w.w = cvt_pk_bf16(lo[6], lo[7]);
@@ -195,12 +134,9 @@
     static constexpr bool PERM = true, AFTER_DRAIN = false;
     bf16_t *KBp, *VBp, *KCp, *VCp;
     float *pk, *pv, *sk, *sv;
-    const float* rc; const float* rs; LnIn ln;
+    const float* rc; const float* rs;
     __device__ __forceinline__ void operator()(const f32x4 (&acc)[2][2][4][2], const Unit& u, int wr, int wc, int fr, int fq) const {
-        const int row0 = u.pm * BM + wr * 64 + fr, pc0 = u.pn * BM + wc * 32 + 8 * fq; const bool isk = u.pn < 4;
-        f32x4 c1a[2], c2a[2], c1g[2], c2g[2];
-#pragma unroll
-        for (int n = 0; n < 2; ++n) { c1a[n] = *(const f32x4*)(ln.c1 + pc0 + 4 * n); c2a[n] = *(const f32x4*)(ln.c2 + pc0 + 4 * n); c1g[n] = *(const f32x4*)(ln.c1 + pc0 + HALF + 4 * n); c2g[n] = *(const f32x4*)(ln.c2 + pc0 + HALF + 4 * n); }
+        const int row0 = u.pm * BM + wr * 64 + fr; const bool isk = u.pn < 4;
 #pragma unroll
         for (int ai = 0; ai < 2; ++ai)
 #pragma unroll
@@ -209,20 +145,15 @@
                 const int pos = pr ? (row & 2047) : 4096 + (rs_ & 63);
                 const size_t brow = pr ? (size_t)row : (size_t)((rs_ >> 6) * 4160 + 4096 + (rs_ & 63));
                 const size_t frow = pr ? (size_t)row : (size_t)rs_;
-                const RowStat st = row_stat(ln.st, row);
-                float v0[8], v1[8];
-#pragma unroll
-                for (int n = 0; n < 2; ++n)
-#pragma unroll
-                    for (int i = 0; i < 4; ++i) { v0[4 * n + i] = st.rstd * (acc[ai][0][m][n][i] - st.mean * c1a[n][i]) + c2a[n][i]; v1[4 * n + i] = st.rstd * (acc[ai][1][m][n][i] - st.mean * c1g[n][i]) + c2g[n][i]; }
                 if (isk) {
                     const int hh = 4 * u.pn + wc;
                     float lo[8], hi[8];
 #pragma unroll
                     for (int n = 0; n < 2; ++n) {
                         const f32x4 c = *(const f32x4*)(rc + pos * 32 + 8 * fq + 4 * n), s = *(const f32x4*)(rs + pos * 32 + 8 * fq + 4 * n);
-#pragma unroll
-                        for (int i = 0; i < 4; ++i) { lo[4 * n + i] = v0[4 * n + i] * c[i] - v1[4 * n + i] * s[i]; hi[4 * n + i] = v0[4 * n + i] * s[i] + v1[4 * n + i] * c[i]; }
+                        const f32x4 x1 = acc[ai][0][m][n], x2 = acc[ai][1][m][n];
+#pragma unroll
+                        for (int i = 0; i < 4; ++i) { lo[4 * n + i] = x1[i] * c[i] - x2[i] * s[i]; hi[4 * n + i] = x1[i] * s[i] + x2[i] * c[i]; }
                     }
                     bf16_t* dst = (pr ? KBp : KCp) + brow * 1024 + 64 * hh + 8 * fq;
                     u32x4 w; w.x = cvt_pk_bf16(lo[0], lo[1]); w.y = cvt_pk_bf16(lo[2], lo[3]); w.z = cvt_pk_bf16(lo[4], lo[5]); w.w = cvt_pk_bf16(lo[6], lo[7]);
@@ -234,13 +165,14 @@
                     *(f32x4*)(fd + 32) = (f32x4){hi[0], hi[1], hi[2], hi[3]}; *(f32x4*)(fd + 36) = (f32x4){hi[4], hi[5], hi[6], hi[7]};
                 } else {
                     const int col0 = (u.pn - 4) * BM + wc * 32 + 8 * fq;
-                    u32x4 w; w.x = cvt_pk_bf16(v0[0], v0[1]); w.y = cvt_pk_bf16(v0[2], v0[3]); w.z = cvt_pk_bf16(v0[4], v0[5]); w.w = cvt_pk_bf16(v0[6], v0[7]);
-                    *(u32x4*)((pr ? VBp : VCp) + brow * 1024 + col0) = w;
-                    w.x = cvt_pk_bf16(v1[0], v1[1]); w.y = cvt_pk_bf16(v1[2], v1[3]); w.z = cvt_pk_bf16(v1[4], v1[5]); w.w = cvt_pk_bf16(v1[6], v1[7]);
-                    *(u32x4*)((pr ? VBp : VCp) + brow * 1024 + col0 + HALF) = w;
-                    float* fd = (pr ? pv : sv) + frow * 1024 + col0;
-                    *(f32x4*)fd = (f32x4){v0[0], v0[1], v0[2], v0[3]}; *(f32x4*)(fd + 4) = (f32x4){v0[4], v0[5], v0[6], v0[7]};
-                    *(f32x4*)(fd + HALF) = (f32x4){v1[0], v1[1], v1[2], v1[3]}; *(f32x4*)(fd + HALF + 4) = (f32x4){v1[4], v1[5], v1[6], v1[7]};
+#pragma unroll
+                    for (int bj = 0; bj < 2; ++bj) {
+                        const f32x4 a0 = acc[ai][bj][m][0], a1 = acc[ai][bj][m][1];
+                        u32x4 w; w.x = cvt_pk_bf16(a0[0], a0[1]); w.y = cvt_pk_bf16(a0[2], a0[3]); w.z = cvt_pk_bf16(a1[0], a1[1]); w.w = cvt_pk_bf16(a1[2], a1[3]);
+                        *(u32x4*)((pr ? VBp : VCp) + brow * 1024 + col0 + bj * HALF) = w;
+                        float* fd = (pr ? pv : sv) + frow * 1024 + col0 + bj * HALF;
+                        *(f32x4*)fd = a0; *(f32x4*)(fd + 4) = a1;
+                    }
                 }
             }
     }
@@ -588,7 +520,7 @@
 #endif
 constexpr int DMODEL = 1024, DFF = 2816, MP = 65536, MS = 2048, MT = MP + MS;
 constexpr int NSTREAM_P = 32, SEQ_P = 2048, NSTREAM_S = 32, SEQ_S = 64, PAST = 4096, KCL = PAST + SEQ_S;
-constexpr int NPHASE = 16;
+constexpr int NPHASE = 22;
 constexpr float LN_EPSF = 1e-5f, RMS_EPSF = 1e-5f;
 constexpr float LAM_INIT = 0.35550906759096924f;
 constexpr size_t O_Y = 0, O_PSR = (size_t)MT * 1024, O_PSI = O_PSR + 131072, O_PK = O_PSI + 131072, O_PV = O_PK + (size_t)MP * 1024,
@@ -607,12 +539,7 @@
 constexpr size_t WS_ZB = WS_HB, WS_QB = WS_HB, WS_O2 = WS_HB + 132 * MiB;
 constexpr size_t WS_KB = WS_HB + 363 * MiB, WS_VB = WS_KB + 128 * MiB;
 constexpr size_t WS_KC = WS_VB + 128 * MiB, WS_VC = WS_KC + 260 * MiB;
-constexpr size_t WS_ST = WS_VC + 260 * MiB;
-constexpr size_t WS_END = WS_ST + 12 * MiB;
-constexpr size_t WS_C12LL = 65536;
-constexpr size_t WS_C12F = WS_S5 + 640 * 1024;
-constexpr int C_IN01 = 0, C_KV = 5632, C_IN10 = 7680, C_Q = 13312, C_IN11 = 14336, NC12 = 19968;
-static_assert(WS_C12LL + 2 * NC12 * 8 <= CTL_ZERO_BYTES && (size_t)10 * MT * 16 <= 12 * MiB, "deferred LayerNorm tables");
+constexpr size_t WS_END = WS_VC + 260 * MiB;
 static_assert(WS_WOUT + 4 * WOUT_BYTES <= WS_WGLU && WS_WIN + 4 * WIN_BYTES <= WS_WOUT, "weight map");
 constexpr int CW_TMO = 0, CW_BAR = 4096;
 constexpr int RING_BYTES = 133120;
@@ -738,16 +665,10 @@
     if (mode == 3 || (mode == 4 && pn < 4)) return 64 * (4 * pn + (jj >> 5)) + 32 * bj + (jj & 31);
     return j;
 }
-__device__ __forceinline__ void p0_transpose_item(const float* W, int K, int ldw, int N, int mode, bf16* WT, LAS float* scr, int item, int lane, const float* gk, const float* bk, long long* c1, long long* c2) {
+__device__ __forceinline__ void p0_transpose_item(const float* W, int K, int ldw, int N, int mode, bf16* WT, LAS float* scr, int item, int lane) {
     const int nblk = N / 32, kb = item / nblk, nb = item % nblk, k0 = 64 * kb, n0 = 32 * nb, s0 = map_col(mode, n0);
-    float p1 = 0.f, p2 = 0.f;
 #pragma unroll 8
-    for (int i = 0; i < 32; ++i) { const int kk = 2 * i + (lane >> 5); float v = W[(size_t)(k0 + kk) * ldw + s0 + (lane & 31)];
-        if (gk) { p2 += v * bk[k0 + kk]; v *= gk[k0 + kk]; p1 += __uint_as_float(f2bf(v) << 16); }
-        scr[kk * 33 + (lane & 31)] = v; }
-    if (gk) { p1 += __shfl_xor(p1, 32); p2 += __shfl_xor(p2, 32);
-        if (lane < 32) { __hip_atomic_fetch_add(c1 + n0 + lane, (long long)__builtin_rint((double)p1 * 4294967296.0), __ATOMIC_RELAXED, __HIP_MEMORY_SCOPE_AGENT);
-                         __hip_atomic_fetch_add(c2 + n0 + lane, (long long)__builtin_rint((double)p2 * 4294967296.0), __ATOMIC_RELAXED, __HIP_MEMORY_SCOPE_AGENT); } }
+    for (int i = 0; i < 32; ++i) { const int kk = 2 * i + (lane >> 5); scr[kk * 33 + (lane & 31)] = W[(size_t)(k0 + kk) * ldw + s0 + (lane & 31)]; }
     LDS_WAIT(); asm volatile("" ::: "memory");
     const int c = lane & 7;
 #pragma unroll
@@ -763,24 +684,30 @@
         *(GAS v4u*)(dst + e + (gap ? (e / blk) * gap : 0)) = o;
     }
 }
-struct P0Args { const float *xp, *xs, *ck, *cv, *win, *wout, *wglu, *wq, *wkv, *wo, *a_re, *a_im, *log_dt, *b_re, *b_im, *ln_g, *ln_b; unsigned char* ws; };
+__device__ __forceinline__ void cache_cvt_part(const float* ck, const float* cv, unsigned char* ws, size_t lo, size_t hi, size_t thr, size_t nthr) {
+    constexpr size_t N8 = (size_t)NSTREAM_S * PAST * 1024 / 8, BLK = (size_t)PAST * 1024, GAP = (size_t)SEQ_S * 1024;
+    for (size_t i = lo + thr; i < hi; i += nthr) {
+        const bool isv = i >= N8; const size_t e = (isv ? i - N8 : i) * 8; const float* src = (isv ? cv : ck) + e;
+        const f32x4 a = __builtin_nontemporal_load((const GAS f32x4*)src), b = __builtin_nontemporal_load((const GAS f32x4*)(src + 4));
+        v4u o; o.x = pk2(a.x, a.y); o.y = pk2(a.z, a.w); o.z = pk2(b.x, b.y); o.w = pk2(b.z, b.w);
+        *(GAS v4u*)((bf16*)(ws + (isv ? WS_VC : WS_KC)) + e + (e / BLK) * GAP) = o;
+    }
+}
+struct P0Args { const float *xp, *xs, *ck, *cv, *win, *wout, *wglu, *wq, *wkv, *wo, *a_re, *a_im, *log_dt, *b_re, *b_im; unsigned char* ws; };
 __device__ __forceinline__ void p0_prologue(const P0Args& A, LAS unsigned char* lds, int vcu, int G, int wave, int lane) {
     LAS float* scr = (LAS float*)(lds + wave * 16384);
     const int gw = vcu * NWAVES + wave, NGW = G * NWAVES;
     unsigned char* ws = A.ws;
     constexpr int I_IN = 16 * 176, I_OUT = 44 * 32, I_GLU = 16 * 64, I_Q = 16 * 32, I_KV = 16 * 64, I_O = 16 * 32;
     constexpr int NITEMS = 4 * I_IN + 4 * I_OUT + I_GLU + I_Q + I_KV + I_O;
-    long long* C1 = (long long*)(ws + WS_C12LL); long long* C2 = C1 + NC12;
     for (int it = gw; it < NITEMS; it += NGW) {
         int r = it;
-        if (r < 4 * I_IN) { const int w = r / I_IN;
-            const int lni = (w == 1) ? 1 : (w == 2) ? 2 : 4, co = (w == 1) ? C_IN01 : (w == 2) ? C_IN10 : C_IN11;
-            p0_transpose_item(A.win + (size_t)w * 1024 * 5632, 1024, 5632, 5632, 1, (bf16*)(ws + WS_WIN + w * WIN_BYTES), scr, r % I_IN, lane, w ? A.ln_g + lni * 1024 : nullptr, A.ln_b + lni * 1024, C1 + co, C2 + co); continue; } r -= 4 * I_IN;
-        if (r < 4 * I_OUT) { const int w = r / I_OUT; p0_transpose_item(A.wout + (size_t)w * 2816 * 1024, 2816, 1024, 1024, 0, (bf16*)(ws + WS_WOUT + w * WOUT_BYTES), scr, r % I_OUT, lane, nullptr, nullptr, nullptr, nullptr); continue; } r -= 4 * I_OUT;
-        if (r < I_GLU) { p0_transpose_item(A.wglu, 1024, 2048, 2048, 2, (bf16*)(ws + WS_WGLU), scr, r, lane, nullptr, nullptr, nullptr, nullptr); continue; } r -= I_GLU;
-        if (r < I_Q) { p0_transpose_item(A.wq, 1024, 1024, 1024, 3, (bf16*)(ws + WS_WQ), scr, r, lane, A.ln_g + 3 * 1024, A.ln_b + 3 * 1024, C1 + C_Q, C2 + C_Q); continue; } r -= I_Q;
-        if (r < I_KV) { p0_transpose_item(A.wkv, 1024, 2048, 2048, 4, (bf16*)(ws + WS_WKV), scr, r, lane, A.ln_g + 2 * 1024, A.ln_b + 2 * 1024, C1 + C_KV, C2 + C_KV); continue; } r -= I_KV;
-        p0_transpose_item(A.wo, 1024, 1024, 1024, 0, (bf16*)(ws + WS_WO), scr, r, lane, nullptr, nullptr, nullptr, nullptr);
+        if (r < 4 * I_IN) { const int w = r / I_IN; p0_transpose_item(A.win + (size_t)w * 1024 * 5632, 1024, 5632, 5632, 1, (bf16*)(ws + WS_WIN + w * WIN_BYTES), scr, r % I_IN, lane); continue; } r -= 4 * I_IN;
+        if (r < 4 * I_OUT) { const int w = r / I_OUT; p0_transpose_item(A.wout + (size_t)w * 2816 * 1024, 2816, 1024, 1024, 0, (bf16*)(ws + WS_WOUT + w * WOUT_BYTES), scr, r % I_OUT, lane); continue; } r -= 4 * I_OUT;
+        if (r < I_GLU) { p0_transpose_item(A.wglu, 1024, 2048, 2048, 2, (bf16*)(ws + WS_WGLU), scr, r, lane); continue; } r -= I_GLU;
+        if (r < I_Q) { p0_transpose_item(A.wq, 1024, 1024, 1024, 3, (bf16*)(ws + WS_WQ), scr, r, lane); continue; } r -= I_Q;
+        if (r < I_KV) { p0_transpose_item(A.wkv, 1024, 2048, 2048, 4, (bf16*)(ws + WS_WKV), scr, r, lane); continue; } r -= I_KV;
+        p0_transpose_item(A.wo, 1024, 1024, 1024, 0, (bf16*)(ws + WS_WO), scr, r, lane);
     }
     const size_t gt = (size_t)gw * 64 + lane, ngt = (size_t)NGW * 64;
     for (size_t it = gt; it < (size_t)KCL * 32; it += ngt) {
@@ -799,11 +726,8 @@
         float* bb = (float*)(ws + WS_S5) + 8192 + it * 32;
         for (int c = 0; c < 16; ++c) { const double br = A.b_re[it * 16 + c], bi = A.b_im[it * 16 + c]; bb[c] = (float)(cre * br - cim * bi); bb[16 + c] = (float)(cre * bi + cim * br); }
     }
-    { v4u* stz = (v4u*)(ws + WS_ST); for (size_t it = gt; it < (size_t)10 * MT; it += ngt) stz[it] = (v4u){0u, 0u, 0u, 0u}; }
     cvt_stream(A.xp, (bf16*)(ws + WS_XB), (size_t)MP * 1024 / 8, 1, 0, gt, ngt);
     cvt_stream(A.xs, (bf16*)(ws + WS_XB) + (size_t)MP * 1024, (size_t)MS * 1024 / 8, 1, 0, gt, ngt);
-    cvt_stream(A.ck, (bf16*)(ws + WS_KC), (size_t)NSTREAM_S * PAST * 1024 / 8, (size_t)PAST * 1024, (size_t)SEQ_S * 1024, gt, ngt);
-    cvt_stream(A.cv, (bf16*)(ws + WS_VC), (size_t)NSTREAM_S * PAST * 1024 / 8, (size_t)PAST * 1024, (size_t)SEQ_S * 1024, gt, ngt);
 }
 
 __device__ __forceinline__ void ln_phase(const bf16* T, const float* g, const float* b, bf16* Xo, float* Yo, int gw, int NGW, int lane) {
@@ -879,7 +803,63 @@
 }
 
 __device__ __forceinline__ float gelu_tanh(float x) { const float t = 1.5957691216057308f * (x + 0.044715f * x * x * x); return x * __builtin_amdgcn_rcpf(1.f + __builtin_amdgcn_exp2f(-1.4426950408889634f * t)); }
-struct S5Args { const bf16* XB; bf16* ZB; const float* s5p; const float *c_re, *c_im, *dsk, *st_re, *st_im; float* out; const long long* st; const float *lng, *lnb; };
+struct S5Args { const bf16* XB; bf16* ZB; const float* s5p; const float *c_re, *c_im, *dsk, *st_re, *st_im; float* out; };
+__device__ __forceinline__ void s5_valu_phase(const S5Args& A, LAS float* ybuf, int gw, int NGW, int lane) {
+    for (int pass = 0; pass < 2; ++pass)
+    for (int wu = gw; wu < 2048; wu += NGW) {
+        const int stream = wu >> 6, g = wu & 63, nch = pass == 0 ? 32 : 1, gp = g * 64 + lane;
+        const size_t row0 = pass == 0 ? (size_t)stream * 2048 : (size_t)MP + (size_t)stream * 64;
+        const float lbr = A.s5p[2 * gp], lbi = A.s5p[2 * gp + 1];
+        float bbr[16], bbi[16], cr[16], ci[16], dk[16];
+#pragma unroll
+        for (int c = 0; c < 16; ++c) { bbr[c] = A.s5p[8192 + gp * 32 + c]; bbi[c] = A.s5p[8192 + gp * 32 + 16 + c]; cr[c] = A.c_re[(g * 16 + c) * 64 + lane]; ci[c] = A.c_im[(g * 16 + c) * 64 + lane]; dk[c] = A.dsk[g * 16 + c]; }
+        float hr = 0.f, hi = 0.f;
+        if (pass == 1) { hr = A.st_re[(stream * 64 + g) * 64 + lane]; hi = A.st_im[(stream * 64 + g) * 64 + lane]; }
+        const bf16* xp = A.XB + (row0 + lane) * 1024 + g * 16;
+        v4u w0 = *(const GAS v4u*)xp, w1 = *(const GAS v4u*)(xp + 8);
+        for (int ch = 0; ch < nch; ++ch) {
+            v4u n0 = w0, n1 = w1;
+            if (ch + 1 < nch) { n0 = *(const GAS v4u*)(xp + (size_t)(ch + 1) * 65536); n1 = *(const GAS v4u*)(xp + (size_t)(ch + 1) * 65536 + 8); }
+#pragma unroll 2
+            for (int t = 0; t < 64; ++t) {
+                unsigned sw[8];
+                sw[0] = __builtin_amdgcn_readlane(w0.x, t); sw[1] = __builtin_amdgcn_readlane(w0.y, t); sw[2] = __builtin_amdgcn_readlane(w0.z, t); sw[3] = __builtin_amdgcn_readlane(w0.w, t);
+                sw[4] = __builtin_amdgcn_readlane(w1.x, t); sw[5] = __builtin_amdgcn_readlane(w1.y, t); sw[6] = __builtin_amdgcn_readlane(w1.z, t); sw[7] = __builtin_amdgcn_readlane(w1.w, t);
+                float bur = 0.f, bui = 0.f;
+#pragma unroll
+                for (int k = 0; k < 8; ++k) { const float u0 = bflo(sw[k]), u1 = bfhi(sw[k]); bur += bbr[2 * k] * u0; bui += bbi[2 * k] * u0; bur += bbr[2 * k + 1] * u1; bui += bbi[2 * k + 1] * u1; }
+                const float nr = lbr * hr - lbi * hi + bur, ni = lbr * hi + lbi * hr + bui; hr = nr; hi = ni;
+                float v[16];
+#pragma unroll
+                for (int c = 0; c < 16; ++c) v[c] = cr[c] * hr - ci[c] * hi;
+                float v8[8], v4[4], v2[2];
+#pragma unroll
+                for (int i = 0; i < 8; ++i) { const bool up = lane >= 32; const float keep = up ? v[i + 8] : v[i], send = up ? v[i] : v[i + 8]; v8[i] = keep + __shfl_xor(send, 32); }
+#pragma unroll
+                for (int i = 0; i < 4; ++i) { const bool up = (lane & 16) != 0; const float keep = up ? v8[i + 4] : v8[i], send = up ? v8[i] : v8[i + 4]; v4[i] = keep + __shfl_xor(send, 16); }
+#pragma unroll
+                for (int i = 0; i < 2; ++i) { const bool up = (lane & 8) != 0; const float keep = up ? v4[i + 2] : v4[i], send = up ? v4[i] : v4[i + 2]; v2[i] = keep + __shfl_xor(send, 8); }
+                float y; { const bool up = (lane & 4) != 0; const float keep = up ? v2[1] : v2[0], send = up ? v2[0] : v2[1]; y = keep + __shfl_xor(send, 4); }
+                y += __shfl_xor(y, 2); y += __shfl_xor(y, 1);
+                if ((lane & 3) == 0) ybuf[t * 17 + (lane >> 2)] = y;
+            }
+            LDS_WAIT(); asm volatile("" ::: "memory");
+            {
+                float z[16];
+                const unsigned ww[8] = {w0.x, w0.y, w0.z, w0.w, w1.x, w1.y, w1.z, w1.w};
+#pragma unroll
+                for (int k = 0; k < 8; ++k) { z[2 * k] = gelu_tanh(ybuf[lane * 17 + 2 * k] + dk[2 * k] * bflo(ww[k])); z[2 * k + 1] = gelu_tanh(ybuf[lane * 17 + 2 * k + 1] + dk[2 * k + 1] * bfhi(ww[k])); }
+                bf16* zp = A.ZB + (row0 + (size_t)ch * 64 + lane) * 1024 + g * 16;
+                v4u o; o.x = pk2(z[0], z[1]); o.y = pk2(z[2], z[3]); o.z = pk2(z[4], z[5]); o.w = pk2(z[6], z[7]); *(GAS v4u*)zp = o;
+                o.x = pk2(z[8], z[9]); o.y = pk2(z[10], z[11]); o.z = pk2(z[12], z[13]); o.w = pk2(z[14], z[15]); *(GAS v4u*)(zp + 8) = o;
+            }
+            LDS_WAIT(); asm volatile("" ::: "memory");
+            w0 = n0; w1 = n1;
+        }
+        float* ore = A.out + (pass == 0 ? O_PSR : O_SSR) + (size_t)(stream * 64 + g) * 64 + lane;
+        ore[0] = hr; ore[131072] = hi;
+    }
+}
 typedef short s5_bf16x8 __attribute__((ext_vector_type(8)));
 typedef float s5_f32x16 __attribute__((ext_vector_type(16)));
 __device__ __forceinline__ int s5_crow(int r, int hi) { return (r & 3) + 8 * (r >> 2) + 4 * hi; }
@@ -913,23 +893,13 @@
         float dk[8];
 #pragma unroll
         for (int j = 0; j < 4; ++j) { dk[j] = A.dsk[g * 16 + 4 * hi + j]; dk[4 + j] = A.dsk[g * 16 + 8 + 4 * hi + j]; }
-        float lg[8], lbv[8];
-#pragma unroll
-        for (int j = 0; j < 4; ++j) { lg[j] = A.lng[g * 16 + 4 * hi + j]; lg[4 + j] = A.lng[g * 16 + 8 + 4 * hi + j]; lbv[j] = A.lnb[g * 16 + 4 * hi + j]; lbv[4 + j] = A.lnb[g * 16 + 8 + 4 * hi + j]; }
         const bf16* up = A.XB + (row0 + p32) * 1024 + g * 16 + 4 * hi;
-        const long long* sp = A.st + 2 * (row0 + p32);
-        v2u u0 = *(const GAS v2u*)up, u1 = *(const GAS v2u*)(up + 8); long long s1 = sp[0], s2 = sp[1];
+        v2u u0 = *(const GAS v2u*)up, u1 = *(const GAS v2u*)(up + 8);
         LAS unsigned* hw = (LAS unsigned*)(hs + hi * 4 * S5_RS + 4 * p32);
         const LAS unsigned char* hr = hs + p32 * S5_RS + 16 * hi;
         for (int sc = 0; sc < nsub; ++sc) {
-            v2u n0 = u0, n1 = u1; long long ns1 = s1, ns2 = s2;
-            if (sc + 1 < nsub) { n0 = *(const GAS v2u*)(up + (size_t)(sc + 1) * 32768); n1 = *(const GAS v2u*)(up + (size_t)(sc + 1) * 32768 + 8); ns1 = sp[(size_t)(sc + 1) * 64]; ns2 = sp[(size_t)(sc + 1) * 64 + 1]; }
-            {
-                const float mean = pg8::ll2f(s1) * (1.f / (1048576.f * 1024.f)), ex2 = pg8::ll2f(s2) * (1.f / (65536.f * 1024.f)), rstd = __builtin_amdgcn_rsqf(ex2 - mean * mean + LN_EPSF);
-                const float x0 = (bflo(u0.x) - mean) * rstd * lg[0] + lbv[0], x1 = (bfhi(u0.x) - mean) * rstd * lg[1] + lbv[1], x2 = (bflo(u0.y) - mean) * rstd * lg[2] + lbv[2], x3 = (bfhi(u0.y) - mean) * rstd * lg[3] + lbv[3];
-                const float x4 = (bflo(u1.x) - mean) * rstd * lg[4] + lbv[4], x5 = (bfhi(u1.x) - mean) * rstd * lg[5] + lbv[5], x6 = (bflo(u1.y) - mean) * rstd * lg[6] + lbv[6], x7 = (bfhi(u1.y) - mean) * rstd * lg[7] + lbv[7];
-                u0.x = pk2(x0, x1); u0.y = pk2(x2, x3); u1.x = pk2(x4, x5); u1.y = pk2(x6, x7);
-            }
+            v2u n0 = u0, n1 = u1;
+            if (sc + 1 < nsub) { n0 = *(const GAS v2u*)(up + (size_t)(sc + 1) * 32768); n1 = *(const GAS v2u*)(up + (size_t)(sc + 1) * 32768 + 8); }
             const v4u uw = {u0.x, u0.y, u1.x, u1.y};
             const s5_bf16x8 ua = __builtin_bit_cast(s5_bf16x8, uw);
             s5_f32x16 xr[2], xi[2];
@@ -973,7 +943,7 @@
                 v2u o; o.x = pk2(z[0], z[1]); o.y = pk2(z[2], z[3]); *(GAS v2u*)zp = o;
                 o.x = pk2(z[4], z[5]); o.y = pk2(z[6], z[7]); *(GAS v2u*)(zp + 8) = o;
             }
-            u0 = n0; u1 = n1; s1 = ns1; s2 = ns2;
+            u0 = n0; u1 = n1;
         }
         if (hi == 0) {
             float* ore = A.out + (pass == 0 ? O_PSR : O_SSR) + (size_t)(stream * 64 + g) * 64 + p32;
@@ -1029,65 +999,71 @@
     const float* RC = (const float*)(ws + WS_RC); const float* RS = (const float*)(ws + WS_RS);
 #define WIN(i) ((const bf16*)(ws + WS_WIN + (size_t)(i) * WIN_BYTES))
 #define WOUT(i) ((const bf16*)(ws + WS_WOUT + (size_t)(i) * WOUT_BYTES))
-    long long* ST = (long long*)(ws + WS_ST);
-#define STK(k) (ST + (size_t)(k) * 2 * MT)
-    const float* C1F = (const float*)(ws + WS_C12F); const float* C2F = C1F + NC12;
-#define LNIN(k, co) pg8::LnIn{STK(k), C1F + (co), C2F + (co)}
-#define LNRES(k) pg8::LnRes{STK(k), ln_g + (k) * 1024, ln_b + (k) * 1024}
-#define FFN_UP(i, Tin, LNF, lnin) do { pg8::Gemm g{Tin, WIN(i), MT, 2 * DFF, DMODEL}; pg8::StaticOrder S; S.init(MT, 2 * DFF, G, bx); pg8::EpiSwiglu<LNF> E{HB, DFF, lnin}; \
-        pg8::gemm_phase<pg8::EpiSwiglu<LNF>, pg8::StaticOrder, true, true>(L, g, S, E); } while (0)
-#define FFN_DOWN(i, Tin, Tout, LNR, lnres, STATS, stout) do { pg8::Gemm g{HB, WOUT(i), MT, DMODEL, DFF}; pg8::StaticOrder S; S.init(MT, DMODEL, G, bx); pg8::EpiResid<LNR, STATS> E{Tin, Tout, 0.5f, lnres, stout}; \
-        pg8::gemm_phase<pg8::EpiResid<LNR, STATS>, pg8::StaticOrder, true, true>(L, g, S, E); } while (0)
-    const pg8::LnIn noin{nullptr, nullptr, nullptr}; const pg8::LnRes nores{nullptr, nullptr, nullptr};
-
-    if (IN(0)) { P0Args A{x_prompt, x_sample, cache_k, cache_v, ffn_w_in, ffn_w_out, w_glu, w_q, w_kv, w_o, a_re, a_im, log_dt, b_re, b_im, ln_g, ln_b, ws}; p0_prologue(A, L, vcu, G, wave, lane);
+#define FFN_UP(i) do { pg8::Gemm g{XB, WIN(i), MT, 2 * DFF, DMODEL}; pg8::StaticOrder S; S.init(MT, 2 * DFF, G, bx); pg8::EpiSwiglu E{HB, DFF}; \
+        pg8::gemm_phase<pg8::EpiSwiglu, pg8::StaticOrder, true, true>(L, g, S, E); } while (0)
+#define FFN_DOWN(i) do { pg8::Gemm g{HB, WOUT(i), MT, DMODEL, DFF}; pg8::StaticOrder S; S.init(MT, DMODEL, G, bx); pg8::EpiResid E{XB, TB, 0.5f}; \
+        pg8::gemm_phase<pg8::EpiResid, pg8::StaticOrder, true, true>(L, g, S, E); } while (0)
+    constexpr size_t CC_N = 2 * (size_t)NSTREAM_S * PAST * 1024 / 8;
+#define CACHE_PART(f0, f1) CACHE_PART_N(1056, f0, f1)
+#define CACHE_PART_N(nwg, f0, f1) do { const int ntail = (nwg) % G; if (bx >= ntail && G > ntail) cache_cvt_part(cache_k, cache_v, ws, (size_t)(CC_N * (f0)), (size_t)(CC_N * (f1)), (size_t)(bx - ntail) * 512 + tid, (size_t)(G - ntail) * 512); } while (0)
+#define LNORM(i, Yo) ln_phase(TB, ln_g + (i) * 1024, ln_b + (i) * 1024, XB, (Yo), gw, NGW, lane)
+
+    if (IN(0)) { P0Args A{x_prompt, x_sample, cache_k, cache_v, ffn_w_in, ffn_w_out, w_glu, w_q, w_kv, w_o, a_re, a_im, log_dt, b_re, b_im, ws}; p0_prologue(A, L, vcu, G, wave, lane);
 #if defined(PROBE_PRO2)
         __syncthreads(); p0_prologue(A, L, vcu, G, wave, lane);
 #endif
     } SEAM(0);
-    if (IN(1)) {
-        {
-            const long long* cl = (const long long*)(ws + WS_C12LL); float* cf = (float*)(ws + WS_C12F);
-            for (int i = gw * 64 + lane; i < 2 * NC12; i += NGW * 64) cf[i] = (float)((double)cl[i] * (1.0 / 4294967296.0));
-        }
-        FFN_UP(0, XB, false, noin);
+    if (IN(1)) { FFN_UP(0);
 #if defined(PROBE_UP2)
-        FFN_UP(0, XB, false, noin);
+        FFN_UP(0);
 #endif
     } SEAM(1);
-    if (IN(2)) { FFN_DOWN(0, XB, TB, false, nores, true, STK(0)); } SEAM(2);
-    if (IN(3)) { S5Args A{TB, ZB, (const float*)(ws + WS_S5), c_re, c_im, ssm_d, st_re, st_im, out, STK(0), ln_g, ln_b};
+    if (IN(2)) { FFN_DOWN(0); CACHE_PART(0.0, 0.27);
+#if defined(PROBE_DOWN2)
+        FFN_DOWN(0);
+#endif
+    } SEAM(2);
+    if (IN(3)) { LNORM(0, nullptr);
+#if defined(PROBE_LN2)
+        LNORM(0, nullptr);
+#endif
+    } SEAM(3);
+    if (IN(4)) { S5Args A{XB, ZB, (const float*)(ws + WS_S5), c_re, c_im, ssm_d, st_re, st_im, out};
+#if defined(S5_VALU)
+                 s5_valu_phase(A, (LAS float*)(L + wave * 4352), gw, NGW, lane);
+#else
                  s5_mfma_phase(A, L + wave * S5_WAVE_LDS, gw, NGW, lane);
+#endif
 #if defined(PROBE_S52)
                  s5_mfma_phase(A, L + wave * S5_WAVE_LDS, gw, NGW, lane);
 #endif
-    } SEAM(3);
-    if (IN(4)) { pg8::Gemm g{ZB, (const bf16*)(ws + WS_WGLU), MT, 2048, DMODEL}; pg8::StaticOrder S; S.init(MT, 2048, G, bx); pg8::EpiGlu E{TB, XB, LNRES(0), STK(1)};
-                 pg8::gemm_phase<pg8::EpiGlu, pg8::StaticOrder, true, true>(L, g, S, E); } SEAM(4);
-    if (IN(5)) { FFN_UP(1, XB, true, LNIN(1, C_IN01));
-#if defined(PROBE_UP2B)
-        FFN_UP(1, XB, true, LNIN(1, C_IN01));
-#endif
-    } SEAM(5);
-    if (IN(6)) { FFN_DOWN(1, XB, TB, true, LNRES(1), true, STK(2)); } SEAM(6);
-    if (IN(7)) { { pg8::Gemm g{TB, (const bf16*)(ws + WS_WKV), MT, 2048, DMODEL}; pg8::StaticOrder S; S.init(MT, 2048, G, bx);
-                   pg8::EpiKV E{KB, VB, KC, VC, out + O_PK, out + O_PV, out + O_SK, out + O_SV, RC, RS, LNIN(2, C_KV)};
-                   pg8::gemm_phase<pg8::EpiKV, pg8::StaticOrder, true, true>(L, g, S, E); }
-                 FFN_UP(2, TB, true, LNIN(2, C_IN10)); } SEAM(7);
-    if (IN(8)) { FFN_DOWN(2, TB, XB, true, LNRES(2), true, STK(3)); } SEAM(8);
-    if (IN(9)) { pg8::Gemm g{XB, (const bf16*)(ws + WS_WQ), MT, DMODEL, DMODEL}; pg8::StaticOrder S; S.init(MT, DMODEL, G, bx); pg8::EpiQ E{QB, RC, RS, attn_body::C2, LNIN(3, C_Q)};
-                 pg8::gemm_phase<pg8::EpiQ, pg8::StaticOrder, true, true>(L, g, S, E); } SEAM(9);
-    if (IN(10)) {
+ } SEAM(4);
+    if (IN(5)) { pg8::Gemm g{ZB, (const bf16*)(ws + WS_WGLU), MT, 2048, DMODEL}; pg8::StaticOrder S; S.init(MT, 2048, G, bx); pg8::EpiGlu E{XB, TB};
+                 pg8::gemm_phase<pg8::EpiGlu, pg8::StaticOrder, true, true>(L, g, S, E); CACHE_PART_N(2112, 0.27, 0.36); } SEAM(5);
+    if (IN(6)) { LNORM(1, nullptr); } SEAM(6);
+    if (IN(7)) { FFN_UP(1); } SEAM(7);
+    if (IN(8)) { FFN_DOWN(1); CACHE_PART(0.36, 0.63); } SEAM(8);
+    if (IN(9)) { LNORM(2, nullptr); } SEAM(9);
+    if (IN(10)) { pg8::Gemm g{XB, (const bf16*)(ws + WS_WKV), MT, 2048, DMODEL}; pg8::StaticOrder S; S.init(MT, 2048, G, G - 1 - bx);
+                  pg8::EpiKV E{KB, VB, KC, VC, out + O_PK, out + O_PV, out + O_SK, out + O_SV, RC, RS};
+                  pg8::gemm_phase<pg8::EpiKV, pg8::StaticOrder, true, true>(L, g, S, E); }
+    if (IN(10)) { FFN_UP(2); } SEAM(11);
+    if (IN(12)) { FFN_DOWN(2); CACHE_PART(0.63, 0.90); } SEAM(12);
+    if (IN(13)) { LNORM(3, nullptr); } SEAM(13);
+    if (IN(14)) { pg8::Gemm g{XB, (const bf16*)(ws + WS_WQ), MT, DMODEL, DMODEL}; pg8::StaticOrder S; S.init(MT, DMODEL, G, bx); pg8::EpiQ E{QB, RC, RS, attn_body::C2};
+                  pg8::gemm_phase<pg8::EpiQ, pg8::StaticOrder, true, true>(L, g, S, E); CACHE_PART(0.90, 1.0); } SEAM(14);
+    if (IN(15)) {
 #if defined(PROBE_ATTN2)
         attention_phase((char*)lds, QB, KB, VB, KC, VC, TB, TB, vcu, G);
 #endif
-        attention_phase((char*)lds, QB, KB, VB, KC, VC, QB, O2, vcu, G); } SEAM(10);
-    if (IN(11)) { combine_phase(QB, O2, attn_lam, subln_g, gw, NGW, lane); } SEAM(11);
-    if (IN(12)) { pg8::Gemm g{QB, (const bf16*)(ws + WS_WO), MT, DMODEL, DMODEL}; pg8::StaticOrder S; S.init(MT, DMODEL, G, bx); pg8::EpiResid<true, true> E{XB, TB, 1.0f, LNRES(3), STK(4)};
-                  pg8::gemm_phase<pg8::EpiResid<true, true>, pg8::StaticOrder, true, true>(L, g, S, E); } SEAM(12);
-    if (IN(13)) { FFN_UP(3, TB, true, LNIN(4, C_IN11)); } SEAM(13);
-    if (IN(14)) { FFN_DOWN(3, TB, XB, true, LNRES(4), false, (long long*)nullptr); } SEAM(14);
-    if (IN(15)) { ln_phase(XB, ln_g + 5 * 1024, ln_b + 5 * 1024, nullptr, out + O_Y, gw, NGW, lane); }
+        attention_phase((char*)lds, QB, KB, VB, KC, VC, QB, O2, vcu, G); } SEAM(15);
+    if (IN(16)) { combine_phase(QB, O2, attn_lam, subln_g, gw, NGW, lane); } SEAM(16);
+    if (IN(17)) { pg8::Gemm g{QB, (const bf16*)(ws + WS_WO), MT, DMODEL, DMODEL}; pg8::StaticOrder S; S.init(MT, DMODEL, G, bx); pg8::EpiResid E{XB, TB, 1.0f};
+                  pg8::gemm_phase<pg8::EpiResid, pg8::StaticOrder, true, true>(L, g, S, E); } SEAM(17);
+    if (IN(18)) { LNORM(4, nullptr); } SEAM(18);
+    if (IN(19)) { FFN_UP(3); } SEAM(19);
+    if (IN(20)) { FFN_DOWN(3); } SEAM(20);
+    if (IN(21)) { LNORM(5, out + O_Y); }
 #undef IN
 #undef SEAM
 }
```
